# Performance work log

Hardware: AMD Instinct MI355X
Metric: run time of the kernel (lower is better)

The kernel has to match this reference:

```python
"""One inference step (DEPTH layers) of a parallel-branch hybrid decoder, run for a prompt group and a sample group that share the same weights.

Each layer: h = RMSNorm(x); one combined input projection of h whose columns are partitioned into
  branch A (sliding-window GQA, window 128, learned per-head sinks, shared T5 relative bias): q, k, v, SiLU gate
  branch B (RWKV-7 time mixing): token-shifted r, k, v, decay low-rank, in-context-rate low-rank, SiLU gate
  two per-channel sigmoid merge gates (one per branch, width D_MODEL).
Each branch output is multiplied by its SiLU gate, projected to D_MODEL, the two are merged by the sigmoid gates,
one output projection is applied, then a plain residual add. A final RMSNorm follows the stack.

Inputs:
  x_prompt (BATCH, SEQ, D_MODEL), x_sample (DEC_BATCH, DEC_SEQ, D_MODEL)
  cache_k_win, cache_v_win (DEPTH, DEC_BATCH, WINDOW, A_KV_HEADS, HEAD_DIM)   last WINDOW key / value rows
  state_wkv (DEPTH, DEC_BATCH, B_HEADS, HEAD_DIM, HEAD_DIM)                    RWKV-7 matrix state [value, key]
  state_shift (DEPTH, DEC_BATCH, SHIFT_W)                                       last projected token-shift row
  weights (see setup_inputs).
Returns the tuple
  (y_prompt (BATCH, SEQ, D_MODEL), y_sample (DEC_BATCH, DEC_SEQ, D_MODEL),
   prompt_k_win (DEPTH, BATCH, WINDOW, A_KV_HEADS, HEAD_DIM), prompt_v_win (same),
   prompt_wkv (DEPTH, BATCH, B_HEADS, HEAD_DIM, HEAD_DIM), prompt_shift (DEPTH, BATCH, SHIFT_W),
   sample_k_win (DEPTH, DEC_BATCH, WINDOW, A_KV_HEADS, HEAD_DIM), sample_v_win (same),
   sample_wkv (DEPTH, DEC_BATCH, B_HEADS, HEAD_DIM, HEAD_DIM), sample_shift (DEPTH, DEC_BATCH, SHIFT_W)).
"""
import math
import jax, jax.numpy as jnp
from jax import lax

D_MODEL = 1024
BATCH = 8
SEQ = 4096
DEPTH = 1
DEC_BATCH = 128
DEC_SEQ = 8
PAST_LEN = 16384

HEAD_DIM = 64
A_HEADS = 16
A_KV_HEADS = 4
A_GROUP = A_HEADS // A_KV_HEADS
A_WIDTH = A_HEADS * HEAD_DIM
KV_WIDTH = A_KV_HEADS * HEAD_DIM
WINDOW = 128
BLOCK = WINDOW
ATTN_SCALE = HEAD_DIM ** -0.5
N_BUCKETS = 32
MAX_DISTANCE = 128
B_HEADS = 16
B_WIDTH = B_HEADS * HEAD_DIM
DECAY_LORA = 64
A_LORA = 64
SHIFT_W = 3 * B_WIDTH + DECAY_LORA + A_LORA
GN_EPS = 64e-5
NORM_EPS = 1e-6
IN_SIZES = (A_WIDTH, KV_WIDTH, KV_WIDTH, A_WIDTH, SHIFT_W, B_WIDTH, D_MODEL, D_MODEL)
IN_COLS = 2 * A_WIDTH + 2 * KV_WIDTH + SHIFT_W + B_WIDTH + 2 * D_MODEL
SHIFT_SIZES = (B_WIDTH, B_WIDTH, B_WIDTH, DECAY_LORA, A_LORA)


def _split(p, sizes):
    out, start = [], 0
    for n in sizes:
        out.append(p[..., start:start + n])
        start += n
    return out


def rmsnorm(x, g):
    xf = x.astype(jnp.float32)
    y = xf * lax.rsqrt(jnp.mean(xf * xf, axis=-1, keepdims=True) + NORM_EPS)
    return (y * g.astype(jnp.float32)).astype(x.dtype)


def t5_bucket(dist):
    max_exact = N_BUCKETS // 2
    d = jnp.maximum(dist, 1).astype(jnp.float32)
    large = max_exact + (jnp.log(d / max_exact) / math.log(MAX_DISTANCE / max_exact)
                         * (N_BUCKETS - max_exact)).astype(jnp.int32)
    large = jnp.minimum(large, N_BUCKETS - 1)
    return jnp.where(dist < max_exact, dist, large)


def window_bias(rel_bias, q_pos, k_pos):
    dist = q_pos[:, None] - k_pos[None, :]
    valid = (dist >= 0) & (dist <= WINDOW)
    bias = rel_bias.astype(jnp.float32)[t5_bucket(jnp.maximum(dist, 0))]
    bias = jnp.moveaxis(bias, -1, 0).reshape(A_KV_HEADS, A_GROUP, q_pos.shape[0], k_pos.shape[0])
    return bias, valid


def sink_softmax(s, sinks):
    sk = sinks.astype(jnp.float32)[..., None]
    m = jnp.maximum(jnp.max(s, axis=-1), sk)
    p = jnp.exp(s - m[..., None])
    denom = jnp.sum(p, axis=-1) + jnp.exp(sk - m)
    return p / denom[..., None]


def swa_banded(q, k, v, rel_bias, sinks):
    Bn, T = q.shape[0], q.shape[1]
    nb = T // BLOCK
    qb = q.reshape(Bn, nb, BLOCK, A_KV_HEADS, A_GROUP, HEAD_DIM)
    kb = k.reshape(Bn, nb, BLOCK, A_KV_HEADS, HEAD_DIM)
    vb = v.reshape(Bn, nb, BLOCK, A_KV_HEADS, HEAD_DIM)
    kband = jnp.concatenate([jnp.concatenate([jnp.zeros_like(kb[:, :1]), kb[:, :-1]], 1), kb], 2)
    vband = jnp.concatenate([jnp.concatenate([jnp.zeros_like(vb[:, :1]), vb[:, :-1]], 1), vb], 2)
    k_pos = jnp.arange(2 * BLOCK)
    bias, valid = window_bias(rel_bias, BLOCK + jnp.arange(BLOCK), k_pos)
    no_prev = (jnp.arange(nb)[:, None, None] == 0) & (k_pos[None, None, :] < BLOCK)
    valid_b = valid[None] & ~no_prev

    def one_sequence(args):
        qs, ks, vs = args
        s = jnp.einsum('nqhgd,nkhd->nhgqk', qs, ks, preferred_element_type=jnp.float32) * ATTN_SCALE + bias
        s = jnp.where(valid_b[:, None, None], s, -jnp.inf)
        p = sink_softmax(s, sinks)
        return jnp.einsum('nhgqk,nkhd->nqhgd', p.astype(vs.dtype), vs)

    o = lax.map(one_sequence, (qb, kband, vband))
    return o.reshape(Bn, T, A_WIDTH)


def swa_with_buffer(q, k, v, k_buf, v_buf, rel_bias, sinks):
    Bn, S = q.shape[0], q.shape[1]
    L = k_buf.shape[1]
    kc = jnp.concatenate([k_buf.astype(k.dtype), k], 1)
    vc = jnp.concatenate([v_buf.astype(v.dtype), v], 1)
    bias, valid = window_bias(rel_bias, L + jnp.arange(S), jnp.arange(L + S))
    s = jnp.einsum('bqhgd,bkhd->bhgqk', q, kc, preferred_element_type=jnp.float32) * ATTN_SCALE + bias
    s = jnp.where(valid, s, -jnp.inf)
    p = sink_softmax(s, sinks)
    o = jnp.einsum('bhgqk,bkhd->bqhgd', p.astype(vc.dtype), vc)
    return o.reshape(Bn, S, A_WIDTH), kc[:, S:], vc[:, S:]


def wkv_scan(r, w, k, v, a, b, S0):
    xs = tuple(jnp.moveaxis(t, 1, 0) for t in (r, w, k, v, a, b))

    def step(S, inp):
        rt, wt, kt, vt, at, bt = inp
        sa = jnp.einsum('bhvk,bhk->bhv', S, at)
        S = S * wt[:, :, None, :] + sa[..., None] * bt[:, :, None, :] + vt[..., None] * kt[:, :, None, :]
        return S, jnp.einsum('bhvk,bhk->bhv', S, rt)

    S_T, ys = lax.scan(step, S0.astype(jnp.float32), xs)
    return jnp.moveaxis(ys, 0, 1), S_T


def rwkv_time_mix(ps, shift0, wkv0, mu, w0, w2, a0, a2, k_k, k_a, r_k, lnx_g, lnx_b):
    Bn, T, _ = ps.shape
    prev = jnp.concatenate([shift0[:, None].astype(ps.dtype), ps[:, :-1]], 1)
    z = ps + (prev - ps) * mu
    r, k, v, wl, al = _split(z, SHIFT_SIZES)
    w_raw = -jax.nn.softplus(-(w0 + jnp.tanh(wl) @ w2)) - 0.5
    decay = jnp.exp(-jnp.exp(w_raw.astype(jnp.float32)))
    a = jax.nn.sigmoid((a0 + al @ a2).astype(jnp.float32))

    def heads(t):
        return t.reshape(Bn, T, B_HEADS, HEAD_DIM).astype(jnp.float32)

    r, k, v, a, decay = heads(r), heads(k), heads(v), heads(a), heads(decay)
    kk = k * k_k.reshape(B_HEADS, HEAD_DIM).astype(jnp.float32)
    kk = kk / jnp.maximum(jnp.sqrt(jnp.sum(kk * kk, axis=-1, keepdims=True)), 1e-12)
    k = k * (1.0 + (a - 1.0) * k_a.reshape(B_HEADS, HEAD_DIM).astype(jnp.float32))
    y, wkv_T = wkv_scan(r, decay, k, v, -kk, kk * a, wkv0)
    mean = jnp.mean(y, axis=-1, keepdims=True)
    var = jnp.mean(jnp.square(y - mean), axis=-1, keepdims=True)
    y = (y - mean) * lax.rsqrt(var + GN_EPS) * lnx_g.reshape(B_HEADS, HEAD_DIM).astype(jnp.float32) \
        + lnx_b.reshape(B_HEADS, HEAD_DIM).astype(jnp.float32)
    y = y + jnp.sum(r * k * r_k.astype(jnp.float32), axis=-1, keepdims=True) * v
    return y.reshape(Bn, T, B_WIDTH).astype(ps.dtype), wkv_T


def mixer_layer(x, k_buf, v_buf, wkv0, shift0, rel_bias, norm_g, w_in, sinks, mu, w0, w2, a0, a2,
                k_k, k_a, r_k, lnx_g, lnx_b, w_out_a, w_out_b, w_o):
    Bn, T, _ = x.shape
    h = rmsnorm(x, norm_g)
    p = jnp.einsum('btd,dc->btc', h, w_in)
    q, k, v, ga, ps, gb, ma, mb = _split(p, IN_SIZES)
    q = q.reshape(Bn, T, A_KV_HEADS, A_GROUP, HEAD_DIM)
    k = k.reshape(Bn, T, A_KV_HEADS, HEAD_DIM)
    v = v.reshape(Bn, T, A_KV_HEADS, HEAD_DIM)
    sinks_g = sinks.reshape(A_KV_HEADS, A_GROUP)
    if k_buf is None:
        o = swa_banded(q, k, v, rel_bias, sinks_g)
        keep = min(WINDOW, T)
        new_k, new_v = k[:, T - keep:], v[:, T - keep:]
        shift0 = jnp.zeros((Bn, SHIFT_W), ps.dtype)
        wkv0 = jnp.zeros((Bn, B_HEADS, HEAD_DIM, HEAD_DIM), jnp.float32)
    else:
        o, new_k, new_v = swa_with_buffer(q, k, v, k_buf, v_buf, rel_bias, sinks_g)
    ya = jnp.einsum('btc,cd->btd', o * jax.nn.silu(ga), w_out_a)
    yb_raw, wkv_T = rwkv_time_mix(ps, shift0, wkv0, mu, w0, w2, a0, a2, k_k, k_a, r_k, lnx_g, lnx_b)
    yb = jnp.einsum('btc,cd->btd', yb_raw * jax.nn.silu(gb), w_out_b)
    merged = jax.nn.sigmoid(ma) * ya + jax.nn.sigmoid(mb) * yb
    out = x + jnp.einsum('btd,de->bte', merged, w_o)
    return out, new_k, new_v, wkv_T, ps[:, -1]


def setup_inputs(seed: int = 0) -> dict:
    key = jax.random.key(seed)
    ks = jax.random.split(key, 24)

    def nrm(k, shape, scale):
        return jax.random.normal(k, shape, jnp.float32) * scale

    win = min(WINDOW, PAST_LEN)
    return {
        "x_prompt": nrm(ks[0], (BATCH, SEQ, D_MODEL), 1.0),
        "x_sample": nrm(ks[1], (DEC_BATCH, DEC_SEQ, D_MODEL), 1.0),
        "cache_k_win": nrm(ks[2], (DEPTH, DEC_BATCH, win, A_KV_HEADS, HEAD_DIM), 1.0),
        "cache_v_win": nrm(ks[3], (DEPTH, DEC_BATCH, win, A_KV_HEADS, HEAD_DIM), 1.0),
        "state_wkv": nrm(ks[4], (DEPTH, DEC_BATCH, B_HEADS, HEAD_DIM, HEAD_DIM), 0.3),
        "state_shift": nrm(ks[5], (DEPTH, DEC_BATCH, SHIFT_W), 1.0),
        "rel_bias": nrm(ks[6], (N_BUCKETS, A_HEADS), 0.3),
        "norm_g": 1.0 + nrm(ks[7], (DEPTH, D_MODEL), 0.02),
        "w_in": nrm(ks[8], (DEPTH, D_MODEL, IN_COLS), D_MODEL ** -0.5),
        "attn_sinks": nrm(ks[9], (DEPTH, A_HEADS), 0.5),
        "shift_mu": jax.random.uniform(ks[10], (DEPTH, SHIFT_W), jnp.float32),
        "rwkv_w0": jax.random.uniform(ks[11], (DEPTH, B_WIDTH), jnp.float32, -4.0, 1.0),
        "rwkv_w2": nrm(ks[12], (DEPTH, DECAY_LORA, B_WIDTH), 0.1 * DECAY_LORA ** -0.5),
        "rwkv_a0": nrm(ks[13], (DEPTH, B_WIDTH), 0.3),
        "rwkv_a2": nrm(ks[14], (DEPTH, A_LORA, B_WIDTH), 0.1 * A_LORA ** -0.5),
        "rwkv_k_k": 0.85 + nrm(ks[15], (DEPTH, B_WIDTH), 0.05),
        "rwkv_k_a": 1.0 + nrm(ks[16], (DEPTH, B_WIDTH), 0.05),
        "rwkv_r_k": nrm(ks[17], (DEPTH, B_HEADS, HEAD_DIM), 0.1),
        "lnx_g": 1.0 + nrm(ks[18], (DEPTH, B_WIDTH), 0.02),
        "lnx_b": nrm(ks[19], (DEPTH, B_WIDTH), 0.02),
        "w_out_a": nrm(ks[20], (DEPTH, A_WIDTH, D_MODEL), A_WIDTH ** -0.5),
        "w_out_b": nrm(ks[21], (DEPTH, B_WIDTH, D_MODEL), B_WIDTH ** -0.5),
        "w_o": nrm(ks[22], (DEPTH, D_MODEL, D_MODEL), D_MODEL ** -0.5),
        "final_g": 1.0 + nrm(ks[23], (D_MODEL,), 0.02),
    }


def reference(x_prompt, x_sample, cache_k_win, cache_v_win, state_wkv, state_shift, rel_bias, norm_g,
              w_in, attn_sinks, shift_mu, rwkv_w0, rwkv_w2, rwkv_a0, rwkv_a2, rwkv_k_k, rwkv_k_a,
              rwkv_r_k, lnx_g, lnx_b, w_out_a, w_out_b, w_o, final_g):
    hp, hs = x_prompt, x_sample
    pk, pv, pw, psh, sk, sv, sw, ssh = [], [], [], [], [], [], [], []
    for l in range(DEPTH):
        lw = (norm_g[l], w_in[l], attn_sinks[l], shift_mu[l], rwkv_w0[l], rwkv_w2[l], rwkv_a0[l],
              rwkv_a2[l], rwkv_k_k[l], rwkv_k_a[l], rwkv_r_k[l], lnx_g[l], lnx_b[l],
              w_out_a[l], w_out_b[l], w_o[l])
        hp, k1, v1, s1, t1 = mixer_layer(hp, None, None, None, None, rel_bias, *lw)
        hs, k2, v2, s2, t2 = mixer_layer(hs, cache_k_win[l], cache_v_win[l], state_wkv[l],
                                         state_shift[l], rel_bias, *lw)
        pk.append(k1); pv.append(v1); pw.append(s1); psh.append(t1)
        sk.append(k2); sv.append(v2); sw.append(s2); ssh.append(t2)
    y_prompt = rmsnorm(hp, final_g)
    y_sample = rmsnorm(hs, final_g)
    prompt_k_win, prompt_v_win = jnp.stack(pk), jnp.stack(pv)
    prompt_wkv, prompt_shift = jnp.stack(pw), jnp.stack(psh)
    sample_k_win, sample_v_win = jnp.stack(sk), jnp.stack(sv)
    sample_wkv, sample_shift = jnp.stack(sw), jnp.stack(ssh)
    return (y_prompt, y_sample, prompt_k_win, prompt_v_win, prompt_wkv, prompt_shift,
            sample_k_win, sample_v_win, sample_wkv, sample_shift)
```

## Files before the change

### kernel.hip

```cpp
#include <hip/hip_runtime.h>
#include <cstdio>
#include <cstdint>
#include <cmath>
namespace pg8 {
#define PG8_LAS __attribute__((address_space(3)))
typedef unsigned short bf16_t;
typedef short bf16x8 __attribute__((ext_vector_type(8)));
typedef float f32x4 __attribute__((ext_vector_type(4)));
typedef unsigned u32x4 __attribute__((ext_vector_type(4)));
constexpr int BM = 256, BK = 64, HALF = 128, HTB = HALF * BK * 2  , STAGE_BYTES = 8 * HTB, NXCD = 8, WGM = 8;

__host__ __device__ __forceinline__ int lds_byte(int r, int c) { const int st = (r >> 4) * 2 + (c >> 5), rr = r & 15, cc = c & 31, ob = rr * 64 + cc * 2; return st * 1024 + (ob ^ (((ob >> 9) & 1) << 5)); }
__host__ __device__ __forceinline__ void stage_rc(int b, int& R, int& C) { const int st = b / 1024, sb = b % 1024, swz = sb ^ (((sb >> 9) & 1) << 5); R = (st >> 1) * 16 + swz / 64; C = (st & 1) * 32 + (swz % 64) / 2; }
__host__ __device__ __forceinline__ int perm32(int rho) { const int n = rho >> 4, i = rho & 15; return 8 * (i >> 2) + 4 * n + (i & 3); }

struct Unit { int pm, pn; };
struct Gemm { const bf16_t* A; const bf16_t* Bt; int M, N, K; };

struct StaticOrder {
    int nM, nN, nwg, G, c;
    __host__ __device__ void init(int M, int N, int G_, int c_) { nM = M / BM; nN = N / BM; nwg = nM * nN; G = G_; c = c_; }
    __host__ __device__ bool next(int i, Unit& u) const {
        const long L = (long)i * G + c; if (L >= nwg) return false;
        int wgid = (int)L; { const int q = nwg / NXCD, r = nwg % NXCD, xcd = wgid % NXCD, off = wgid / NXCD; wgid = (xcd < r ? xcd * (q + 1) : r * (q + 1) + (xcd - r) * q) + off; }
        const int nig = WGM * nN, gid = wgid / nig, fm = gid * WGM, gsz = (nM - fm) < WGM ? (nM - fm) : WGM;
        u.pm = fm + ((wgid % nig) % gsz); u.pn = (wgid % nig) / gsz; return true;
    }
    __device__ __forceinline__ void a_ready(const Unit&) const {}
    __device__ __forceinline__ void done(const Unit&) const {}
};

__device__ __forceinline__ unsigned cvt_pk_bf16(float lo, float hi) { unsigned r; asm volatile("v_cvt_pk_bf16_f32 %0, %1, %2" : "=v"(r) : "v"(lo), "v"(hi)); return r; }
typedef float f32x2 __attribute__((ext_vector_type(2)));
template <class Epi, class Sched, bool ALIGN_EPI = false, bool SP2 = false>
__device__ __forceinline__ void gemm_phase(PG8_LAS unsigned char* lds, const Gemm g, const Sched& S, const Epi& E) {
    const int tid = threadIdx.x, wid = __builtin_amdgcn_readfirstlane(tid >> 6), lane = tid & 63, wr = wid >> 2, wc = wid & 3, fr = lane & 15, fq = lane >> 4;
    const int K = g.K, nt = K / BK;
    unsigned voffA[2], voffB[2];
#pragma unroll
    for (int i = 0; i < 2; ++i) { int R, C; stage_rc(tid * 16 + i * 8192, R, C); const int Rb = Epi::PERM ? ((R & ~31) + perm32(R & 31)) : R;
        voffA[i] = (unsigned)(R * K + C) * 2u; voffB[i] = (unsigned)(Rb * K + C) * 2u; }
    const size_t kstep = (size_t)(BK * 2);
    const size_t hstep = (size_t)HALF * K * 2;
    const size_t tstep = 2 * hstep;
    const unsigned ldsw = (unsigned)wid * 1024u;
    const int aoff = lds_byte(wr * 64 + fr, fq * 8), boff = lds_byte(wc * 32 + fr, fq * 8);
#define PG8_SA(b, h) (((b) * 2 + (h)) * HTB)
#define PG8_SB(b, h) ((4 + (b) * 2 + (h)) * HTB)
#define PG8_STAGE(bufoff, gbase, voff) do { _Pragma("unroll") for (int _i = 0; _i < 2; ++_i) \
        __builtin_amdgcn_global_load_lds((const unsigned*)((const char*)(gbase) + (voff)[_i]), (PG8_LAS unsigned*)(lds + (bufoff) + ldsw + _i * 8192), 16, 0, 0); } while (0)
#define PG8_LDA(dst, b, h) do { _Pragma("unroll") for (int m = 0; m < 4; ++m) _Pragma("unroll") for (int k = 0; k < 2; ++k) dst[m][k] = *(const PG8_LAS bf16x8*)(lds + PG8_SA(b, h) + aoff + m * 2048 + k * 1024); } while (0)
#define PG8_LDB(dst, b, h) do { _Pragma("unroll") for (int n = 0; n < 2; ++n) _Pragma("unroll") for (int k = 0; k < 2; ++k) dst[n][k] = *(const PG8_LAS bf16x8*)(lds + PG8_SB(b, h) + boff + n * 2048 + k * 1024); } while (0)
#define PG8_MMA(ai, bj, At, Bt) do { __builtin_amdgcn_s_setprio(1); _Pragma("unroll") for (int m = 0; m < 4; ++m) _Pragma("unroll") for (int n = 0; n < 2; ++n) _Pragma("unroll") for (int k = 0; k < 2; ++k) \
        acc[ai][bj][m][n] = __builtin_amdgcn_mfma_f32_16x16x32_bf16(Bt[n][k], At[m][k], acc[ai][bj][m][n], 0, 0, 0); __builtin_amdgcn_s_setprio(0); } while (0)
#define PG8_WAIT_V(n) asm volatile("s_waitcnt vmcnt(" #n ")" ::: "memory")
#define PG8_WAIT_L(n) asm volatile("s_waitcnt lgkmcnt(" #n ")" ::: "memory")
#define PG8_BAR __builtin_amdgcn_s_barrier()
#define PG8_SCHED __builtin_amdgcn_sched_barrier(0)
    Unit cur, nxt; int ui = 0;
    if (!S.next(0, cur)) return;
    f32x4 acc[2][2][4][2];
#pragma unroll
    for (int a = 0; a < 2; ++a)
#pragma unroll
        for (int b = 0; b < 2; ++b)
#pragma unroll
            for (int m = 0; m < 4; ++m)
#pragma unroll
                for (int n = 0; n < 2; ++n) acc[a][b][m][n] = (f32x4){0.f, 0.f, 0.f, 0.f};
    bf16x8 At[4][2], B0[2][2], B1[2][2];
    const char* cA = (const char*)g.A + (size_t)cur.pm * tstep; const char* cB = (const char*)g.Bt + (size_t)cur.pn * tstep;
    S.a_ready(cur);
    if constexpr (SP2) {
        PG8_STAGE(PG8_SB(0, 0), cB, voffB); PG8_STAGE(PG8_SB(0, 1), cB + hstep, voffB); PG8_STAGE(PG8_SA(0, 0), cA, voffA); PG8_STAGE(PG8_SA(0, 1), cA + hstep, voffA);
        if (wr == 1) PG8_BAR;
        PG8_WAIT_V(2); PG8_BAR;
        PG8_STAGE(PG8_SB(1, 0), cB + kstep, voffB); PG8_STAGE(PG8_SA(1, 0), cA + kstep, voffA); PG8_STAGE(PG8_SB(1, 1), cB + hstep + kstep, voffB);
        PG8_WAIT_V(6); PG8_BAR;
    } else {
        PG8_STAGE(PG8_SB(0, 0), cB, voffB); PG8_STAGE(PG8_SA(0, 0), cA, voffA); PG8_STAGE(PG8_SB(0, 1), cB + hstep, voffB); PG8_STAGE(PG8_SA(0, 1), cA + hstep, voffA);
        if (wr == 1) PG8_BAR;
        PG8_WAIT_V(4); PG8_BAR;
        PG8_STAGE(PG8_SB(1, 0), cB + kstep, voffB); PG8_STAGE(PG8_SA(1, 0), cA + kstep, voffA); PG8_STAGE(PG8_SB(1, 1), cB + hstep + kstep, voffB);
        PG8_WAIT_V(6); PG8_BAR;
    }
    for (;;) {
        const bool has_next = S.next(ui + 1, nxt);
        const char* nA = has_next ? (const char*)g.A + (size_t)nxt.pm * tstep : cA; const char* nB = has_next ? (const char*)g.Bt + (size_t)nxt.pn * tstep : cB;
        for (int t = 0; t < nt; t += 2) {
            const bool last = (t == nt - 2);
            const char* a1 = cA + (size_t)(t + 1) * kstep;
            const char* a2 = last ? nA : cA + (size_t)(t + 2) * kstep; const char* b2 = last ? nB : cB + (size_t)(t + 2) * kstep;
            const char* a3 = a2 + kstep; const char* b3 = b2 + kstep;
            if (last && has_next) S.a_ready(nxt);
            if constexpr (SP2) {
            PG8_LDB(B0, 0, 0); PG8_LDB(B1, 0, 1); PG8_SCHED; PG8_LDA(At, 0, 0); PG8_STAGE(PG8_SA(1, 1), a1 + hstep, voffA);
            PG8_WAIT_V(8); PG8_WAIT_L(0); PG8_BAR; PG8_MMA(0, 0, At, B0); PG8_MMA(0, 1, At, B1); PG8_BAR; PG8_SCHED;
            PG8_LDA(At, 0, 1); PG8_STAGE(PG8_SB(0, 0), b2, voffB); PG8_STAGE(PG8_SB(0, 1), b2 + hstep, voffB); PG8_STAGE(PG8_SA(0, 0), a2, voffA);
            PG8_WAIT_V(8); PG8_WAIT_L(0); PG8_BAR; PG8_MMA(1, 0, At, B0); PG8_MMA(1, 1, At, B1); PG8_BAR; PG8_SCHED;
            PG8_LDB(B0, 1, 0); PG8_LDB(B1, 1, 1); PG8_SCHED; PG8_LDA(At, 1, 0); PG8_STAGE(PG8_SA(0, 1), a2 + hstep, voffA);
            PG8_WAIT_V(8); PG8_WAIT_L(0); PG8_BAR; PG8_MMA(0, 0, At, B0); PG8_MMA(0, 1, At, B1); PG8_BAR; PG8_SCHED;
            PG8_LDA(At, 1, 1); PG8_STAGE(PG8_SB(1, 0), b3, voffB); PG8_STAGE(PG8_SB(1, 1), b3 + hstep, voffB); PG8_STAGE(PG8_SA(1, 0), a3, voffA);
            PG8_WAIT_V(8); PG8_WAIT_L(0); PG8_BAR; PG8_MMA(1, 0, At, B0); PG8_MMA(1, 1, At, B1); PG8_BAR; PG8_SCHED;
            } else {
            PG8_LDB(B0, 0, 0); PG8_SCHED; PG8_LDA(At, 0, 0); PG8_STAGE(PG8_SA(1, 1), a1 + hstep, voffA);
            PG8_WAIT_L(8); PG8_BAR; PG8_WAIT_L(0); PG8_MMA(0, 0, At, B0); PG8_BAR; PG8_SCHED;
            PG8_LDB(B1, 0, 1); PG8_STAGE(PG8_SB(0, 0), b2, voffB);
            PG8_BAR; PG8_WAIT_L(0); PG8_MMA(0, 1, At, B1); PG8_BAR;
            PG8_LDA(At, 0, 1); PG8_STAGE(PG8_SA(0, 0), a2, voffA);
            PG8_BAR; PG8_WAIT_L(0); PG8_MMA(1, 0, At, B0); PG8_BAR; PG8_SCHED;
            PG8_STAGE(PG8_SB(0, 1), b2 + hstep, voffB);
            PG8_WAIT_V(6); PG8_BAR; PG8_MMA(1, 1, At, B1); PG8_BAR;
            PG8_LDB(B0, 1, 0); PG8_SCHED; PG8_LDA(At, 1, 0); PG8_STAGE(PG8_SA(0, 1), a2 + hstep, voffA);
            PG8_WAIT_L(8); PG8_BAR; PG8_WAIT_L(0); PG8_MMA(0, 0, At, B0); PG8_BAR; PG8_SCHED;
            PG8_LDB(B1, 1, 1); PG8_STAGE(PG8_SB(1, 0), b3, voffB);
            PG8_BAR; PG8_WAIT_L(0); PG8_MMA(0, 1, At, B1); PG8_BAR;
            PG8_LDA(At, 1, 1); PG8_STAGE(PG8_SA(1, 0), a3, voffA);
            PG8_BAR; PG8_WAIT_L(0); PG8_MMA(1, 0, At, B0); PG8_BAR; PG8_SCHED;
            PG8_STAGE(PG8_SB(1, 1), b3 + hstep, voffB);
            PG8_WAIT_V(6); PG8_BAR; PG8_MMA(1, 1, At, B1); PG8_BAR;
            }
        }
        if constexpr (ALIGN_EPI) { if (wr == 0) PG8_BAR; }
        if constexpr (!Epi::AFTER_DRAIN) { E(acc, cur, wr, wc, fr, fq); S.done(cur); }
        if (!has_next) break;
#pragma unroll
        for (int a = 0; a < 2; ++a)
#pragma unroll
            for (int b = 0; b < 2; ++b)
#pragma unroll
                for (int m = 0; m < 4; ++m)
#pragma unroll
                    for (int n = 0; n < 2; ++n) acc[a][b][m][n] = (f32x4){0.f, 0.f, 0.f, 0.f};
        cur = nxt; cA = nA; cB = nB; ++ui;
        if constexpr (ALIGN_EPI) { if (wr == 1) PG8_BAR; }
    }
    PG8_WAIT_V(0);
    if constexpr (!ALIGN_EPI) { if (wr == 0) PG8_BAR; }
    PG8_BAR;
    if constexpr (Epi::AFTER_DRAIN) { E.fused(acc, cur, wr, wc, fr, fq, lds, wid, lane); S.done(cur); }
#undef PG8_SA
#undef PG8_SB
#undef PG8_STAGE
#undef PG8_LDA
#undef PG8_LDB
#undef PG8_MMA
#undef PG8_WAIT_V
#undef PG8_WAIT_L
#undef PG8_BAR
#undef PG8_SCHED
}
}

constexpr int DM = 1024, NBATCH = 8, SEQ = 4096, DECB = 128, DECS = 8;
constexpr int MP = NBATCH * SEQ, MS = DECB * DECS, MT = MP + MS;
constexpr int HD = 64, NH = 16, NKV = 4, WIN = 128, KVW = 256;
constexpr int SHW = 3200, INC = 8832;
constexpr int N1A = 2560, N1B = 6400, N1 = N1A + N1B;
constexpr float NORM_EPS = 1e-6f, GN_EPS = 64e-5f;

constexpr size_t O_Y = 0;
constexpr size_t O_PKW = (size_t)MT * DM;
constexpr size_t O_PVW = O_PKW + (size_t)NBATCH * WIN * KVW;
constexpr size_t O_PWKV = O_PVW + (size_t)NBATCH * WIN * KVW;
constexpr size_t O_PSH = O_PWKV + (size_t)NBATCH * NH * HD * HD;
constexpr size_t O_SKW = O_PSH + (size_t)NBATCH * SHW;
constexpr size_t O_SVW = O_SKW + (size_t)DECB * WIN * KVW;
constexpr size_t O_SWKV = O_SVW + (size_t)DECB * WIN * KVW;
constexpr size_t O_SSH = O_SWKV + (size_t)DECB * NH * HD * HD;
constexpr size_t O_END = O_SSH + (size_t)DECB * SHW;
static_assert(O_END == 52864000, "output size");

constexpr size_t MiB = 1u << 20;
constexpr size_t WS_CTL = 0, CTL_ZERO_BYTES = 1 * MiB;
constexpr size_t WS_SS = 512 * 1024;
constexpr size_t WS_ZROW = 900 * 1024;
constexpr size_t WS_SROW = 1 * MiB;
constexpr size_t WS_W1T = 2 * MiB;
constexpr size_t WS_WAT = 20 * MiB, WS_WBT = 22 * MiB, WS_WOT = 24 * MiB;
constexpr size_t WS_XN = 26 * MiB;
constexpr size_t WS_Q = 92 * MiB;
constexpr size_t WS_K = 158 * MiB;
constexpr size_t WS_V = WS_K + (size_t)MT * KVW * 2;
constexpr size_t WS_GA = 191 * MiB;
constexpr size_t WS_PS = 257 * MiB;
constexpr size_t WS_RING = 464 * MiB;
constexpr size_t WS_END = 512 * MiB;
static_assert(WS_W1T + (size_t)N1 * DM * 2 <= WS_WAT && WS_V + (size_t)MT * KVW * 2 <= WS_GA && WS_PS + (size_t)MT * SHW * 2 <= WS_END, "ws map");

constexpr int CW_BAR = 4096;

constexpr int RING_BYTES = 131072;
constexpr int LDSCTL_OFF = RING_BYTES, MISC_OFF = LDSCTL_OFF + 320, SMALL_OFF = LDSCTL_OFF + 1024;
constexpr int LDS_BYTES = 163840;
constexpr int NWAVES = 8, NTHR = 512;

#define GAS __attribute__((address_space(1)))
#define LAS __attribute__((address_space(3)))
typedef unsigned short bf16;
typedef unsigned v4u __attribute__((ext_vector_type(4)));
typedef unsigned v2u __attribute__((ext_vector_type(2)));
typedef float f32x4 __attribute__((ext_vector_type(4)));
typedef float f32x16 __attribute__((ext_vector_type(16)));
typedef short bf16x8 __attribute__((ext_vector_type(8)));
typedef GAS unsigned gu32;
#define RLX_AGENT __ATOMIC_RELAXED, __HIP_MEMORY_SCOPE_AGENT
#define LDS_WAIT() asm volatile("s_waitcnt lgkmcnt(0)" ::: "memory")
#define VM_WAIT() asm volatile("s_waitcnt vmcnt(0)" ::: "memory")
__device__ __forceinline__ unsigned f2bf(float f) { unsigned u = __builtin_bit_cast(unsigned, f); return (u + 0x7fffu + ((u >> 16) & 1u)) >> 16; }
__device__ __forceinline__ unsigned pk2(float lo, float hi) { return f2bf(lo) | (f2bf(hi) << 16); }
__device__ __forceinline__ float bflo(unsigned u) { return __builtin_bit_cast(float, u << 16); }
__device__ __forceinline__ float bfhi(unsigned u) { return __builtin_bit_cast(float, u & 0xffff0000u); }
__device__ __forceinline__ float sigmoidf_(float x) { return __builtin_amdgcn_rcpf(1.0f + __expf(-x)); }

#define XB_TMO      128
#define XB_XCNT(j)  (256  + 64 * (j))
#define XB_XSUB(j)  (1280 + 64 * (j))
#define XB_XGEN(j)  (2304 + 64 * (j))
#define XB_TOP      3328
#define XB_TOPGEN   3392
#define XCD_BAR_WORDS 3456
#define XB_SPIN_CAP (1u << 23)
__device__ __forceinline__ unsigned xb_ld(unsigned* p)              { return __hip_atomic_load(p, __ATOMIC_RELAXED, __HIP_MEMORY_SCOPE_AGENT); }
__device__ __forceinline__ unsigned xb_add(unsigned* p, unsigned v) { return __hip_atomic_fetch_add(p, v, __ATOMIC_RELAXED, __HIP_MEMORY_SCOPE_AGENT); }
__device__ __forceinline__ unsigned xb_xcc_id() { return (unsigned)__builtin_amdgcn_s_getreg((3 << 11) | 20) & 0xFu; }
#define XB_SPIN(cond, bar) do { unsigned _sp = 0; while (cond) { __builtin_amdgcn_s_sleep(1); \
    if ((++_sp & 255u) == 0u) { if (xb_ld(&(bar)[XB_TMO])) break; if (_sp > XB_SPIN_CAP) { atomicAdd(&(bar)[XB_TMO], 1u); break; } } } } while (0)
struct XcdBarrier { unsigned* bar; unsigned x; volatile LAS unsigned* st; };
__device__ __forceinline__ XcdBarrier xcd_barrier_post(unsigned* bar, volatile LAS unsigned* st) {
    XcdBarrier b; b.bar = bar; b.x = xb_xcc_id(); b.st = st;
    if (threadIdx.x == 0) (void)xb_add(&bar[XB_XCNT(b.x)], 1u);
    return b;
}
__device__ __forceinline__ void xcd_barrier_complete(unsigned* bar, unsigned x, unsigned& nloc, unsigned& nx) {
    const unsigned G = gridDim.x * gridDim.y * gridDim.z;
    unsigned sum, cnt, mine, sp = 0u;
    for (;;) {
        sum = 0u; cnt = 0u; mine = 0u;
#pragma unroll
        for (unsigned j = 0; j < 16; ++j) { const unsigned c = xb_ld(&bar[XB_XCNT(j)]); sum += c; cnt += (c > 0u) ? 1u : 0u; mine = (j == x) ? c : mine; }
        if (sum == G) break;
        __builtin_amdgcn_s_sleep(1);
        if ((++sp & 255u) == 0u) { if (xb_ld(&bar[XB_TMO])) break; if (sp > XB_SPIN_CAP) { atomicAdd(&bar[XB_TMO], 1u); break; } }
    }
    nloc = mine > 0u ? mine : 1u; nx = cnt > 0u ? cnt : 1u;
}
__device__ __forceinline__ void xcd_barrier(const XcdBarrier& b) {
    asm volatile("s_waitcnt vmcnt(0)" ::: "memory");
    __syncthreads();
    if (threadIdx.x == 0) {
        unsigned* bar = b.bar;
        __builtin_amdgcn_s_waitcnt(0);
        unsigned nloc = b.st[0], nx = b.st[1];
        if (nloc == 0u) { xcd_barrier_complete(bar, b.x, nloc, nx); b.st[0] = nloc; b.st[1] = nx; }
        const unsigned old = xb_add(&bar[XB_XSUB(b.x)], 1u);
        const unsigned gen = old / nloc;
        if (old + 1u == (gen + 1u) * nloc) {
            __builtin_amdgcn_fence(__ATOMIC_RELEASE, "agent");
            asm volatile("s_waitcnt vmcnt(0)" ::: "memory");
            const unsigned og = xb_add(&bar[XB_TOP], 1u);
            const unsigned tg = og / nx;
            if (og + 1u == (tg + 1u) * nx) xb_add(&bar[XB_TOPGEN], 1u);
            else XB_SPIN(xb_ld(&bar[XB_TOPGEN]) == tg, bar);
            __builtin_amdgcn_fence(__ATOMIC_ACQUIRE, "agent");
            xb_add(&bar[XB_XGEN(b.x)], 1u);
            asm volatile("s_waitcnt vmcnt(0)" ::: "memory");
        } else {
            XB_SPIN(xb_ld(&bar[XB_XGEN(b.x)]) == gen, bar);
            __builtin_amdgcn_fence(__ATOMIC_ACQUIRE, "agent");
            asm volatile("s_waitcnt vmcnt(0)" ::: "memory");
        }
    }
    __syncthreads();
}

struct Args { const float* in[24]; float* out; unsigned char* ws; int ph_lo, ph_hi; };
static_assert(sizeof(Args) == 24 * 8 + 8 + 8 + 8, "no padding");
struct Frame {
    LAS unsigned char* lds;
    int wave, G, vcu;
    float* out; unsigned char* ws;
};
__device__ __forceinline__ int lane_id() { return (int)__builtin_amdgcn_mbcnt_hi(~0u, __builtin_amdgcn_mbcnt_lo(~0u, 0u)); }
enum { I_XP = 0, I_XS, I_CK, I_CV, I_SWKV, I_SSHIFT, I_RELB, I_NORMG, I_WIN, I_SINK, I_MU, I_W0, I_W2, I_A0, I_A2, I_KK, I_KA, I_RK, I_LNG, I_LNB, I_WOA, I_WOB, I_WO, I_FING };

__device__ __forceinline__ float wave_sum(float v) {
#pragma unroll
    for (int o = 1; o < 64; o <<= 1) v += __shfl_xor(v, o);
    return v;
}

__device__ __forceinline__ void p0_transpose_item(const float* W, int ldw, int srccol0, int K, bf16* WT, int dstrow0, LAS float* scr, int kb, int lane) {
    const int k0 = 64 * kb;
    if (srccol0 >= 0) {
#pragma unroll 8
        for (int i = 0; i < 32; ++i) { const int kk = 2 * i + (lane >> 5); scr[kk * 33 + (lane & 31)] = W[(size_t)(k0 + kk) * ldw + srccol0 + (lane & 31)]; }
    }
    LDS_WAIT(); asm volatile("" ::: "memory");
    const int c = lane & 7;
#pragma unroll
    for (int j = 0; j < 4; ++j) { const int n = (lane >> 3) + 8 * j; const LAS float* s = scr + (8 * c) * 33 + n;
        v4u o = (v4u){0u, 0u, 0u, 0u};
        if (srccol0 >= 0) { o.x = pk2(s[0 * 33], s[1 * 33]); o.y = pk2(s[2 * 33], s[3 * 33]); o.z = pk2(s[4 * 33], s[5 * 33]); o.w = pk2(s[6 * 33], s[7 * 33]); }
        *(GAS v4u*)(WT + (size_t)(dstrow0 + n) * K + k0 + 8 * c) = o; }
    LDS_WAIT(); asm volatile("" ::: "memory");
}
__device__ __forceinline__ void rms_row_to_bf16(const float* xrow, const float* g, bf16* orow, int lane) {
    const GAS f32x4* xr = (const GAS f32x4*)xrow + lane; const GAS f32x4* gr = (const GAS f32x4*)g + lane;
    f32x4 v[4]; float s = 0.f;
#pragma unroll
    for (int j = 0; j < 4; ++j) { v[j] = xr[64 * j]; s += (v[j].x * v[j].x + v[j].y * v[j].y) + (v[j].z * v[j].z + v[j].w * v[j].w); }
    const float sc = 1.0f / sqrtf(wave_sum(s) * (1.f / DM) + NORM_EPS);
    GAS v2u* o8 = (GAS v2u*)orow + lane;
#pragma unroll
    for (int j = 0; j < 4; ++j) { const f32x4 gv = gr[64 * j]; v2u o; o.x = pk2(v[j].x * sc * gv.x, v[j].y * sc * gv.y); o.y = pk2(v[j].z * sc * gv.z, v[j].w * sc * gv.w); o8[64 * j] = o; }
}
__device__ __forceinline__ void p0_prologue(const Frame& F, const Args& AR) {
    const int lane = lane_id();
    LAS float* scr = (LAS float*)(F.lds + F.wave * 16384);
    const int gw = F.vcu * NWAVES + F.wave, NGW = F.G * NWAVES;
    constexpr int I_1 = 16 * (N1 / 32), I_S = 16 * 32, NITEMS = I_1 + 3 * I_S;
    bf16* W1T = (bf16*)(F.ws + WS_W1T);
    for (int it = gw; it < NITEMS; it += NGW) {
        int r = it;
        if (r < I_1) { const int kb = r / (N1 / 32), nb = r % (N1 / 32), n0 = 32 * nb;
            const int src = n0 < 5760 ? n0 : (n0 < 5888 ? -1 : n0 - 128);
            p0_transpose_item(AR.in[I_WIN], INC, src, DM, W1T, n0, scr, kb, lane); continue; }
        r -= I_1;
        const int which = r / I_S; r -= which * I_S;
        const float* W = which == 0 ? AR.in[I_WOA] : (which == 1 ? AR.in[I_WOB] : AR.in[I_WO]);
        bf16* WT = (bf16*)(F.ws + (which == 0 ? WS_WAT : (which == 1 ? WS_WBT : WS_WOT)));
        p0_transpose_item(W, DM, 32 * (r % 32), DM, WT, 32 * (r % 32), scr, r / 32, lane);
    }
    { bf16* SR = (bf16*)(F.ws + WS_SROW); const float* ss = AR.in[I_SSHIFT];
      for (int i = gw * 64 + lane; i < DECB * SHW / 4; i += NGW * 64) { const f32x4 v = *(const f32x4*)(ss + (size_t)i * 4); v2u w; w.x = pk2(v.x, v.y); w.y = pk2(v.z, v.w); *(v2u*)(SR + (size_t)i * 4) = w; } }
    bf16* XN = (bf16*)(F.ws + WS_XN);
    for (int m = gw; m < MT; m += NGW) {
        const float* xr = m < MP ? AR.in[I_XP] + (size_t)m * DM : AR.in[I_XS] + (size_t)(m - MP) * DM;
        rms_row_to_bf16(xr, AR.in[I_NORMG], XN + (size_t)m * DM, lane);
    }
}

struct EpiG1 {
    static constexpr bool PERM = true, AFTER_DRAIN = false;
    int part; unsigned char* ws; float* out; int pn_off;
    __device__ __forceinline__ void operator()(const f32x4 (&acc)[2][2][4][2], const pg8::Unit& u, int wr, int wc, int fr, int fq) const {
        bf16* dst; int ld, act = 0, valid = 256, side = 0;
        const int pn = u.pn + pn_off;
        if (part == 0) {
            if (pn < 4) { dst = (bf16*)(ws + WS_Q) + pn * 256; ld = DM; }
            else if (pn == 4) { dst = (bf16*)(ws + WS_K); ld = KVW; side = 1; }
            else if (pn == 5) { dst = (bf16*)(ws + WS_V); ld = KVW; side = 2; }
            else { dst = (bf16*)(ws + WS_GA) + (pn - 6) * 256; ld = DM; act = 1; }
        } else {
            if (pn < 13) { dst = (bf16*)(ws + WS_PS) + pn * 256; ld = SHW; side = 3; if (pn == 12) valid = 128; }
            else if (pn < 17) { dst = (bf16*)(ws + WS_GA) + (pn - 13) * 256; ld = DM; act = 1; }
            else if (pn < 21) { dst = (bf16*)out + (pn - 17) * 256; ld = DM; act = 2; }
            else { dst = (bf16*)out + (size_t)MT * DM + (pn - 21) * 256; ld = DM; act = 2; }
        }
        const int rt0 = wr * 64 + fr, cit0 = wc * 32 + 8 * fq;
#pragma unroll
        for (int ai = 0; ai < 2; ++ai)
#pragma unroll
            for (int m = 0; m < 4; ++m) { bf16* rowp = dst + (size_t)(u.pm * 256 + rt0 + ai * 128 + m * 16) * ld + cit0;
#pragma unroll
                for (int bj = 0; bj < 2; ++bj) { if (bj * 128 >= valid) continue;
                    f32x4 v0 = acc[ai][bj][m][0], v1 = acc[ai][bj][m][1];
                    if (act) {
#pragma unroll
                        for (int e = 0; e < 4; ++e) { const float s0 = sigmoidf_(v0[e]), s1 = sigmoidf_(v1[e]); v0[e] = act == 1 ? v0[e] * s0 : s0; v1[e] = act == 1 ? v1[e] * s1 : s1; }
                    }
                    pg8::u32x4 w; w.x = pg8::cvt_pk_bf16(v0[0], v0[1]); w.y = pg8::cvt_pk_bf16(v0[2], v0[3]); w.z = pg8::cvt_pk_bf16(v1[0], v1[1]); w.w = pg8::cvt_pk_bf16(v1[2], v1[3]);
                    *(pg8::u32x4*)(rowp + bj * 128) = w; } }
        int r0 = rt0, c0 = cit0;
        if (side) asm volatile("" : "+v"(r0), "+v"(c0));
        if (side == 1 || side == 2) {
            if (u.pm < 128) {
                if ((u.pm & 15) == 15) { float* base = out + (side == 1 ? O_PKW : O_PVW) + (size_t)(u.pm >> 4) * WIN * KVW;
#pragma unroll
                    for (int m = 0; m < 4; ++m) { float* rp = base + (size_t)(r0 + m * 16) * KVW + c0;
#pragma unroll
                        for (int bj = 0; bj < 2; ++bj)
#pragma unroll
                            for (int n = 0; n < 2; ++n) *(f32x4*)(rp + bj * 128 + 4 * n) = acc[1][bj][m][n]; } }
            } else { float* base = out + (side == 1 ? O_SKW : O_SVW);
#pragma unroll
                for (int ai = 0; ai < 2; ++ai)
#pragma unroll
                    for (int m = 0; m < 4; ++m) { const int rs = (u.pm - 128) * 256 + r0 + ai * 128 + m * 16; float* rp = base + ((size_t)(rs >> 3) * WIN + 120 + (rs & 7)) * KVW + c0;
#pragma unroll
                        for (int bj = 0; bj < 2; ++bj)
#pragma unroll
                            for (int n = 0; n < 2; ++n) *(f32x4*)(rp + bj * 128 + 4 * n) = acc[ai][bj][m][n]; }
            }
        } else if (side == 3) {
            if (u.pm < 128) {
                if ((u.pm & 15) == 15 && wr == 1 && fr == 15) { float* rp = out + O_PSH + (size_t)(u.pm >> 4) * SHW + pn * 256 + c0;
#pragma unroll
                    for (int bj = 0; bj < 2; ++bj) { if (bj * 128 >= valid) continue;
#pragma unroll
                        for (int n = 0; n < 2; ++n) *(f32x4*)(rp + bj * 128 + 4 * n) = acc[1][bj][3][n]; } }
            } else if ((fr & 7) == 7) {
#pragma unroll
                for (int ai = 0; ai < 2; ++ai)
#pragma unroll
                    for (int m = 0; m < 4; ++m) { const int rs = (u.pm - 128) * 256 + r0 + ai * 128 + m * 16; float* rp = out + O_SSH + (size_t)(rs >> 3) * SHW + pn * 256 + c0;
#pragma unroll
                        for (int bj = 0; bj < 2; ++bj) { if (bj * 128 >= valid) continue;
#pragma unroll
                            for (int n = 0; n < 2; ++n) *(f32x4*)(rp + bj * 128 + 4 * n) = acc[ai][bj][m][n]; } }
            }
        }
    }
};
struct EpiGate {
    static constexpr bool PERM = true, AFTER_DRAIN = false;
    int mode; const bf16* gate; const bf16* tin; bf16* dst;
    __device__ __forceinline__ void operator()(const f32x4 (&acc)[2][2][4][2], const pg8::Unit& u, int wr, int wc, int fr, int fq) const {
        const int rt0 = u.pm * 256 + wr * 64 + fr, c0 = u.pn * 256 + wc * 32 + 8 * fq;
#pragma unroll
        for (int ai = 0; ai < 2; ++ai)
#pragma unroll
            for (int m = 0; m < 4; ++m) { const size_t ro = (size_t)(rt0 + ai * 128 + m * 16) * DM + c0;
#pragma unroll
                for (int bj = 0; bj < 2; ++bj) {
                    const v4u g = *(const v4u*)(gate + ro + bj * 128);
                    f32x4 v0 = acc[ai][bj][m][0], v1 = acc[ai][bj][m][1];
                    v0[0] *= bflo(g.x); v0[1] *= bfhi(g.x); v0[2] *= bflo(g.y); v0[3] *= bfhi(g.y); v1[0] *= bflo(g.z); v1[1] *= bfhi(g.z); v1[2] *= bflo(g.w); v1[3] *= bfhi(g.w);
                    if (mode == 1) { const v4u t = *(const v4u*)(tin + ro + bj * 128);
                        v0[0] += bflo(t.x); v0[1] += bfhi(t.x); v0[2] += bflo(t.y); v0[3] += bfhi(t.y); v1[0] += bflo(t.z); v1[1] += bfhi(t.z); v1[2] += bflo(t.w); v1[3] += bfhi(t.w); }
                    pg8::u32x4 w; w.x = pg8::cvt_pk_bf16(v0[0], v0[1]); w.y = pg8::cvt_pk_bf16(v0[2], v0[3]); w.z = pg8::cvt_pk_bf16(v1[0], v1[1]); w.w = pg8::cvt_pk_bf16(v1[2], v1[3]);
                    *(pg8::u32x4*)(dst + ro + bj * 128) = w; } }
    }
};
struct EpiOut {
    static constexpr bool PERM = false, AFTER_DRAIN = false;
    const float* xp; const float* xs; float* out; float* ss;
    __device__ __forceinline__ void operator()(const f32x4 (&acc)[2][2][4][2], const pg8::Unit& u, int wr, int wc, int fr, int fq) const {
        const int rt0 = u.pm * 256 + wr * 64 + fr, c0 = u.pn * 256 + wc * 32 + 4 * fq;
#pragma unroll
        for (int ai = 0; ai < 2; ++ai)
#pragma unroll
            for (int m = 0; m < 4; ++m) { const int row = rt0 + ai * 128 + m * 16;
                const float* xr = (row < MP ? xp + (size_t)row * DM : xs + (size_t)(row - MP) * DM) + c0; float* orow = out + (size_t)row * DM + c0; float s = 0.f;
#pragma unroll
                for (int bj = 0; bj < 2; ++bj)
#pragma unroll
                    for (int n = 0; n < 2; ++n) { const f32x4 xv = *(const f32x4*)(xr + bj * 128 + n * 16); const f32x4 o = xv + acc[ai][bj][m][n];
                        *(f32x4*)(orow + bj * 128 + n * 16) = o; s += (o[0] * o[0] + o[1] * o[1]) + (o[2] * o[2] + o[3] * o[3]); }
                s += __shfl_xor(s, 16); s += __shfl_xor(s, 32);
                if (fq == 0) atomicAdd(ss + row, s); }
    }
};

__device__ const unsigned char T5B[132] = {0, 1, 2, 3, 4, 5, 6, 7, 8, 9, 10, 11, 12, 13, 14, 15, 16, 16, 16, 17, 17, 18, 18, 18, 19, 19, 19, 20, 20, 20, 20, 21, 21, 21, 21, 22, 22, 22, 22, 22, 23, 23, 23, 23, 23, 23, 24, 24, 24, 24, 24, 24, 25, 25, 25, 25, 25, 25, 25, 26, 26, 26, 26, 26, 26, 26, 26, 27, 27, 27, 27, 27, 27, 27, 27, 27, 27, 28, 28, 28, 28, 28, 28, 28, 28, 28, 28, 29, 29, 29, 29, 29, 29, 29, 29, 29, 29, 29, 29, 30, 30, 30, 30, 30, 30, 30, 30, 30, 30, 30, 30, 30, 30, 31, 31, 31, 31, 31, 31, 31, 31, 31, 31, 31, 31, 31, 31, 31, 31, 31, 31, 31};
constexpr int AT_KP = 144, AT_VP = 520, AT_VT_OFF = 256 * AT_KP, AT_BT_OFF = AT_VT_OFF + 64 * AT_VP;
__device__ __forceinline__ int crow(int r, int hi) { return (r & 3) + 8 * (r >> 2) + 4 * hi; }

template <int MODE>
__device__ __forceinline__ void attn_task(const Frame& F, const Args& AR, bf16* OB_, int b, int kvh, int n, int g_, int i) {
    LAS unsigned char* KL = F.lds; LAS unsigned char* VT = F.lds + AT_VT_OFF; LAS float* BT = (LAS float*)(F.lds + AT_BT_OFF);
    const int lane = lane_id(), q = lane & 31, hi = lane >> 5;
    int g, mq, dq;
    if (MODE == 0) { g = g_; mq = b * SEQ + n * 128 + 32 * i + q; dq = 128 + q; }
    else { g = q >> 3; mq = MP + b * DECS + (q & 7); dq = 128 + (q & 7); }
    const int h = kvh * 4 + g;
    bf16* QO = (bf16*)(F.ws + WS_Q); const bf16* GA = (const bf16*)(F.ws + WS_GA);
    bf16x8 qf[4];
    { const bf16* qp = QO + (size_t)mq * DM + h * HD + 8 * hi;
#pragma unroll
      for (int s = 0; s < 4; ++s) qf[s] = *(const bf16x8*)(qp + 16 * s); }
    const int kt0 = MODE == 0 ? i : 0;
    f32x16 sc[5];
    const float sink = AR.in[I_SINK][h];
    const LAS float* bt = BT + g * 192 + 32 + dq - 4 * hi;
    float mx = sink;
#pragma unroll
    for (int t = 0; t < 5; ++t) { const LAS unsigned char* kp = KL + (32 * (kt0 + t) + q) * AT_KP + 16 * hi; f32x16 a = {0.f, 0.f, 0.f, 0.f, 0.f, 0.f, 0.f, 0.f, 0.f, 0.f, 0.f, 0.f, 0.f, 0.f, 0.f, 0.f};
#pragma unroll
        for (int s = 0; s < 4; ++s) { const bf16x8 kf = *(const LAS bf16x8*)(kp + 32 * s); a = __builtin_amdgcn_mfma_f32_32x32x16_bf16(kf, qf[s], a, 0, 0, 0); }
        const bool dead = (MODE == 0) && n == 0 && (i + t) < 4;
#pragma unroll
        for (int r = 0; r < 16; ++r) { const int kb0 = 32 * t + (r & 3) + 8 * (r >> 2);
            float sv = a[r] * 0.125f + bt[-kb0]; sv = dead ? -INFINITY : sv; a[r] = sv; mx = fmaxf(mx, sv); }
        sc[t] = a;
        __builtin_amdgcn_sched_barrier(0); }
    mx = fmaxf(mx, __shfl_xor(mx, 32));
    float sum = 0.f;
#pragma unroll
    for (int t = 0; t < 5; ++t)
#pragma unroll
        for (int r = 0; r < 16; ++r) { const float p = __expf(sc[t][r] - mx); sum += p; sc[t][r] = p; }
    sum += __shfl_xor(sum, 32); sum += __expf(sink - mx);
    const float inv = 1.0f / sum;
    f32x16 o[2];
#pragma unroll
    for (int d = 0; d < 2; ++d) o[d] = (f32x16){0.f, 0.f, 0.f, 0.f, 0.f, 0.f, 0.f, 0.f, 0.f, 0.f, 0.f, 0.f, 0.f, 0.f, 0.f, 0.f};
#pragma unroll
    for (int t = 0; t < 5; ++t)
#pragma unroll
        for (int s2 = 0; s2 < 2; ++s2) {
            v4u pw; pw.x = pk2(sc[t][8 * s2 + 0], sc[t][8 * s2 + 1]); pw.y = pk2(sc[t][8 * s2 + 2], sc[t][8 * s2 + 3]); pw.z = pk2(sc[t][8 * s2 + 4], sc[t][8 * s2 + 5]); pw.w = pk2(sc[t][8 * s2 + 6], sc[t][8 * s2 + 7]);
            const bf16x8 pb = __builtin_bit_cast(bf16x8, pw);
#pragma unroll
            for (int d = 0; d < 2; ++d) { const LAS unsigned char* vp = VT + (32 * d + q) * AT_VP + (32 * (kt0 + t) + 16 * s2 + 4 * hi) * 2;
                const v2u lo = *(const LAS v2u*)vp, hi2 = *(const LAS v2u*)(vp + 16);
                v4u aw; aw.x = lo.x; aw.y = lo.y; aw.z = hi2.x; aw.w = hi2.y;
                o[d] = __builtin_amdgcn_mfma_f32_32x32x16_bf16(__builtin_bit_cast(bf16x8, aw), pb, o[d], 0, 0, 0); }
            __builtin_amdgcn_sched_barrier(0); }
    bf16* op = OB_ + (size_t)mq * DM + h * HD; const bf16* gp = GA + (size_t)mq * DM + h * HD;
#pragma unroll
    for (int d = 0; d < 2; ++d)
#pragma unroll
        for (int rq = 0; rq < 4; ++rq) { const int dv0 = 32 * d + 8 * rq + 4 * hi; const v2u gv = *(const v2u*)(gp + dv0);
            v2u w; w.x = pk2(o[d][4 * rq + 0] * inv * bflo(gv.x), o[d][4 * rq + 1] * inv * bfhi(gv.x)); w.y = pk2(o[d][4 * rq + 2] * inv * bflo(gv.y), o[d][4 * rq + 3] * inv * bfhi(gv.y));
            *(v2u*)(op + dv0) = w; }
}

__device__ __forceinline__ void attn_unit(const Frame& F, const Args& AR, int unit, bf16* OB_) {
    LAS unsigned char* KL = F.lds; LAS unsigned char* VT = F.lds + AT_VT_OFF; LAS float* BT = (LAS float*)(F.lds + AT_BT_OFF);
    const bf16* Kb = (const bf16*)(F.ws + WS_K); const bf16* Vb = (const bf16*)(F.ws + WS_V);
    const int tid = F.wave * 64 + lane_id();
    __syncthreads();
    int b, kvh, n = 0;
    const bool sample = unit >= 1024;
    if (!sample) {
        kvh = unit & 3; n = (unit >> 2) & 31; b = unit >> 7;
        const int t0 = (n - 1) * 128;
#pragma unroll
        for (int it = 0; it < 4; ++it) { const int c = it * NTHR + tid, key = c >> 3, part = c & 7, tok = t0 + key; v4u val = (v4u){0u, 0u, 0u, 0u};
            if (tok >= 0) val = *(const v4u*)(Kb + (size_t)(b * SEQ + tok) * KVW + kvh * HD + part * 8);
            *(LAS v4u*)(KL + key * AT_KP + part * 16) = val; }
#pragma unroll
        for (int it = 0; it < 4; ++it) { const int c = it * NTHR + tid, key = c & 255, part = c >> 8, tok = t0 + key; v4u val = (v4u){0u, 0u, 0u, 0u};
            if (tok >= 0) val = *(const v4u*)(Vb + (size_t)(b * SEQ + tok) * KVW + kvh * HD + part * 8);
            LAS bf16* vt = (LAS bf16*)(VT + (part * 8) * AT_VP + key * 2);
            vt[0 * (AT_VP / 2)] = (bf16)val.x; vt[1 * (AT_VP / 2)] = (bf16)(val.x >> 16); vt[2 * (AT_VP / 2)] = (bf16)val.y; vt[3 * (AT_VP / 2)] = (bf16)(val.y >> 16);
            vt[4 * (AT_VP / 2)] = (bf16)val.z; vt[5 * (AT_VP / 2)] = (bf16)(val.z >> 16); vt[6 * (AT_VP / 2)] = (bf16)val.w; vt[7 * (AT_VP / 2)] = (bf16)(val.w >> 16); }
    } else {
        const int su = unit - 1024; kvh = su & 3; b = su >> 2;
        for (int c = tid; c < 160 * 8; c += NTHR) {
            { const int key = c >> 3, part = c & 7; v4u val = (v4u){0u, 0u, 0u, 0u};
              if (key < 128) { const float* src = AR.in[I_CK] + ((size_t)(b * WIN + key) * NKV + kvh) * HD + part * 8; const f32x4 a = *(const f32x4*)src, bb = *(const f32x4*)(src + 4);
                  val.x = pk2(a.x, a.y); val.y = pk2(a.z, a.w); val.z = pk2(bb.x, bb.y); val.w = pk2(bb.z, bb.w);
                  if (key >= 8) { float* d = F.out + O_SKW + ((size_t)(b * WIN + key - 8) * NKV + kvh) * HD + part * 8; *(f32x4*)d = a; *(f32x4*)(d + 4) = bb; } }
              else if (key < 136) val = *(const v4u*)(Kb + (size_t)(MP + b * DECS + key - 128) * KVW + kvh * HD + part * 8);
              *(LAS v4u*)(KL + key * AT_KP + part * 16) = val; }
            { const int key = c % 160, part = c / 160; v4u val = (v4u){0u, 0u, 0u, 0u};
              if (key < 128) { const float* src = AR.in[I_CV] + ((size_t)(b * WIN + key) * NKV + kvh) * HD + part * 8; const f32x4 a = *(const f32x4*)src, bb = *(const f32x4*)(src + 4);
                  val.x = pk2(a.x, a.y); val.y = pk2(a.z, a.w); val.z = pk2(bb.x, bb.y); val.w = pk2(bb.z, bb.w);
                  if (key >= 8) { float* d = F.out + O_SVW + ((size_t)(b * WIN + key - 8) * NKV + kvh) * HD + part * 8; *(f32x4*)d = a; *(f32x4*)(d + 4) = bb; } }
              else if (key < 136) val = *(const v4u*)(Vb + (size_t)(MP + b * DECS + key - 128) * KVW + kvh * HD + part * 8);
              LAS bf16* vt = (LAS bf16*)(VT + (part * 8) * AT_VP + key * 2);
              vt[0 * (AT_VP / 2)] = (bf16)val.x; vt[1 * (AT_VP / 2)] = (bf16)(val.x >> 16); vt[2 * (AT_VP / 2)] = (bf16)val.y; vt[3 * (AT_VP / 2)] = (bf16)(val.y >> 16);
              vt[4 * (AT_VP / 2)] = (bf16)val.z; vt[5 * (AT_VP / 2)] = (bf16)(val.z >> 16); vt[6 * (AT_VP / 2)] = (bf16)val.w; vt[7 * (AT_VP / 2)] = (bf16)(val.w >> 16); }
        }
    }
    for (int idx = tid; idx < 4 * 192; idx += NTHR) { const int g = idx / 192, d = idx - g * 192 - 32; BT[idx] = (d >= 0 && d <= 128) ? AR.in[I_RELB][(int)T5B[d] * NH + kvh * 4 + g] : -INFINITY; }
    __syncthreads();
    if (!sample) { for (int task = F.wave; task < 16; task += NWAVES) attn_task<0>(F, AR, OB_, b, kvh, n, task >> 2, task & 3); }
    else if (F.wave == 0) attn_task<1>(F, AR, OB_, b, kvh, 0, 0, 0);
}

namespace s3 {
constexpr int P68 = 136, P36 = 72;
constexpr int W2T = 0, A2T = W2T + 64 * P68, PAR = A2T + 64 * P68, YT = PAR + 12 * 256  , XCH = YT + 2 * 4608  , GCRK = XCH + 1280  , SCR = GCRK + 12 * 384;
constexpr int RM0 = 0, RM1 = 2304, IMGV = 4608, IMG2 = 9216, SCRW = 13824;
constexpr int END = SCR + 6 * SCRW;
static_assert(END <= RING_BYTES && (YT % 16) == 0 && (SCR % 16) == 0, "scan LDS map");
constexpr int R_R2 = 0, R_Y02 = 4096, R_G = 8192, R_H = 16384, R_V = 24576, R_GC = 28672, R_RK = 28928, R_SIZE = 29184, RING = 12;
constexpr size_t RING_BYTES_WG = (size_t)RING * R_SIZE;
static_assert(128 * RING_BYTES_WG <= 48 * MiB && 64 * RING_BYTES_WG <= 33 * MiB, "record rings: prompt workgroups at WS_RING, sample workgroups in the K/V region");
}
typedef float f32x2_t __attribute__((ext_vector_type(2))); typedef __bf16 bf16x2_t __attribute__((ext_vector_type(2)));
__device__ __forceinline__ unsigned cvtpk(float lo, float hi) { f32x2_t v = {lo, hi}; bf16x2_t b = __builtin_convertvector(v, bf16x2_t); return __builtin_bit_cast(unsigned, b); }
__device__ __forceinline__ bf16x8 frag_nat(LAS const unsigned char* base, int pitch, int row, int col0) {
    LAS const unsigned char* p = base + row * pitch + col0 * 2; const v2u a = *(LAS const v2u*)p, b = *(LAS const v2u*)(p + 8);
    v4u w; w.x = a.x; w.y = a.y; w.z = b.x; w.w = b.y; return __builtin_bit_cast(bf16x8, w); }
__device__ __forceinline__ bf16x8 frag_perm(LAS const unsigned char* base, int pitch, int row, int c0, int hi) {
    LAS const unsigned char* p = base + row * pitch + (c0 + 4 * hi) * 2; const v2u a = *(LAS const v2u*)p, b = *(LAS const v2u*)(p + 16);
    v4u w; w.x = a.x; w.y = a.y; w.z = b.x; w.w = b.y; return __builtin_bit_cast(bf16x8, w); }
__device__ __forceinline__ bf16x8 pk8(const f32x16& x, int s) {
    v4u w; w.x = cvtpk(x[8 * s + 0], x[8 * s + 1]); w.y = cvtpk(x[8 * s + 2], x[8 * s + 3]); w.z = cvtpk(x[8 * s + 4], x[8 * s + 5]); w.w = cvtpk(x[8 * s + 6], x[8 * s + 7]); return __builtin_bit_cast(bf16x8, w); }
__device__ __forceinline__ bf16x8 pk8f(const float* x) { v4u w; w.x = cvtpk(x[0], x[1]); w.y = cvtpk(x[2], x[3]); w.z = cvtpk(x[4], x[5]); w.w = cvtpk(x[6], x[7]); return __builtin_bit_cast(bf16x8, w); }
__device__ __forceinline__ void store_rm(LAS unsigned char* base, int pitch, const f32x16& x, int q, int hi) {
#pragma unroll
    for (int r = 0; r < 16; r += 2) { const unsigned w = cvtpk(x[r], x[r + 1]);
        *(LAS bf16*)(base + crow(r, hi) * pitch + 2 * q) = (bf16)w; *(LAS bf16*)(base + crow(r + 1, hi) * pitch + 2 * q) = (bf16)(w >> 16); }
}
__device__ __forceinline__ void store16bf(unsigned char* p, const f32x16& x) {
    v4u a, b; a.x = cvtpk(x[0], x[1]); a.y = cvtpk(x[2], x[3]); a.z = cvtpk(x[4], x[5]); a.w = cvtpk(x[6], x[7]); b.x = cvtpk(x[8], x[9]); b.y = cvtpk(x[10], x[11]); b.z = cvtpk(x[12], x[13]); b.w = cvtpk(x[14], x[15]);
    *(v4u*)p = a; *(v4u*)(p + 16) = b; }
__device__ __forceinline__ f32x16 load16bf(const unsigned char* p) {
    const v4u a = *(const v4u*)p, b = *(const v4u*)(p + 16);
    return (f32x16){bflo(a.x), bfhi(a.x), bflo(a.y), bfhi(a.y), bflo(a.z), bfhi(a.z), bflo(a.w), bfhi(a.w), bflo(b.x), bfhi(b.x), bflo(b.y), bfhi(b.y), bflo(b.z), bfhi(b.z), bflo(b.w), bfhi(b.w)}; }
#define MFMA32(a, b, c) __builtin_amdgcn_mfma_f32_32x32x16_bf16((a), (b), (c), 0, 0, 0)
#define ZERO16 ((f32x16){0.f, 0.f, 0.f, 0.f, 0.f, 0.f, 0.f, 0.f, 0.f, 0.f, 0.f, 0.f, 0.f, 0.f, 0.f, 0.f})
#define DPPV(x, ctrl, rowmask) __builtin_bit_cast(float, __builtin_amdgcn_update_dpp(0, __builtin_bit_cast(int, (x)), (ctrl), (rowmask), 0xF, true))
__device__ __forceinline__ float tanh_fast(float x) { return 1.0f - 2.0f * __builtin_amdgcn_rcpf(__expf(2.0f * x) + 1.0f); }
__device__ __forceinline__ float xhalf_sum(float x) { return x + __shfl_xor(x, 32); }

__device__ __forceinline__ void s1_stage(LAS unsigned char* stg, const bf16* PS, size_t row0, const bf16* vrow, int col0, int nrows, int lane) {
    v4u x[5];
#pragma unroll
    for (int i = 0; i < 5; ++i) { const int p = lane + 64 * i; int row = p >> 3; const int piece = p & 7; if (row > nrows) row = nrows;
        const bf16* rp = (row == 0 && vrow) ? vrow : PS + (row0 + row - 1) * SHW;
        if (i < 4 || lane < 8) x[i] = *(const v4u*)(rp + col0 + piece * 8); }
#pragma unroll
    for (int i = 0; i < 5; ++i) { const int p = lane + 64 * i; const int row = p >> 3, piece = p & 7;
        if (i < 4 || lane < 8) { LAS unsigned char* d = stg + row * 136 + piece * 16; *(LAS v2u*)d = (v2u){x[i].x, x[i].y}; *(LAS v2u*)(d + 8) = (v2u){x[i].z, x[i].w}; } }
}
__device__ __forceinline__ f32x4 s1_z4(LAS const unsigned char* stg, int t, int off, f32x4 mu, bool act) {
    const v2u cu = *(LAS const v2u*)(stg + (t + 1) * 136 + off), pu = *(LAS const v2u*)(stg + t * 136 + off);
    const f32x4 cur = {bflo(cu.x), bfhi(cu.x), bflo(cu.y), bfhi(cu.y)}, prv = {bflo(pu.x), bfhi(pu.x), bflo(pu.y), bfhi(pu.y)};
    f32x4 z = cur + (prv - cur) * mu;
    if (!act) z = (f32x4){0.f, 0.f, 0.f, 0.f};
    return z;
}

__device__ __forceinline__ void s1_chunk(const Args& AR, LAS unsigned char* L, LAS unsigned char* scr, unsigned char* rec, LAS float* gcrk, const bf16* PS, size_t row0, const bf16* vrow  , int h, int ntok, int lane_) {
    int lane = lane_; asm volatile("" : "+v"(lane));
    const int t = lane & 31, hh = lane >> 5;
    const bool act = t < ntok;
    LAS unsigned char* stg = scr + s3::RM0;
    float lw[32]; unsigned asgp[16];
    {
        bf16x8 TWf[4], ALf[4];
        s1_stage(stg, PS, row0, vrow, 3072, ntok, lane);
#pragma unroll
        for (int s = 0; s < 4; ++s) { const int jb = 16 * s + 8 * hh;
            const f32x4 w0 = s1_z4(stg, t, jb * 2, *(LAS const f32x4*)(L + s3::PAR + 10 * 256 + jb * 4), act), w1 = s1_z4(stg, t, jb * 2 + 8, *(LAS const f32x4*)(L + s3::PAR + 10 * 256 + (jb + 4) * 4), act);
            const float tw[8] = {tanh_fast(w0[0]), tanh_fast(w0[1]), tanh_fast(w0[2]), tanh_fast(w0[3]), tanh_fast(w1[0]), tanh_fast(w1[1]), tanh_fast(w1[2]), tanh_fast(w1[3])};
            TWf[s] = pk8f(tw); }
        __builtin_amdgcn_sched_barrier(0);
        s1_stage(stg, PS, row0, vrow, 3136, ntok, lane);
#pragma unroll
        for (int s = 0; s < 4; ++s) { const int jb = 16 * s + 8 * hh;
            const f32x4 a0 = s1_z4(stg, t, jb * 2, *(LAS const f32x4*)(L + s3::PAR + 11 * 256 + jb * 4), act), a1 = s1_z4(stg, t, jb * 2 + 8, *(LAS const f32x4*)(L + s3::PAR + 11 * 256 + (jb + 4) * 4), act);
            const float al[8] = {a0[0], a0[1], a0[2], a0[3], a1[0], a1[1], a1[2], a1[3]};
            ALf[s] = pk8f(al); }
        __builtin_amdgcn_sched_barrier(0);
        f32x16 uw[2] = {ZERO16, ZERO16}, ua[2] = {ZERO16, ZERO16};
#pragma unroll
        for (int ct = 0; ct < 2; ++ct)
#pragma unroll
            for (int s = 0; s < 4; ++s) { uw[ct] = MFMA32(frag_nat(L + s3::W2T, s3::P68, 32 * ct + t, 16 * s + 8 * hh), TWf[s], uw[ct]);
                                          ua[ct] = MFMA32(frag_nat(L + s3::A2T, s3::P68, 32 * ct + t, 16 * s + 8 * hh), ALf[s], ua[ct]);
                                          if (s & 1) __builtin_amdgcn_sched_barrier(0); }
#pragma unroll
        for (int u = 0; u < 8; ++u) { const int chb = 8 * u + 4 * hh; const f32x4 w0 = *(LAS const f32x4*)(L + s3::PAR + 0 * 256 + chb * 4), a0 = *(LAS const f32x4*)(L + s3::PAR + 1 * 256 + chb * 4);
            float ag[4];
#pragma unroll
            for (int j = 0; j < 4; ++j) { const int sl = 4 * u + j;
                lw[sl] = act ? -0.6065306597126334f * sigmoidf_(uw[sl >> 4][sl & 15] + w0[j]) : 0.f; ag[j] = sigmoidf_(ua[sl >> 4][sl & 15] + a0[j]); }
            asgp[2 * u] = cvtpk(ag[0], ag[1]); asgp[2 * u + 1] = cvtpk(ag[2], ag[3]);
            if (u & 1) __builtin_amdgcn_sched_barrier(0); }
    }
    __builtin_amdgcn_sched_barrier(0);
#define Lc lw
#pragma unroll
    for (int sl = 0; sl < 32; ++sl) { float x = lw[sl];
        x += DPPV(x, 0x111, 0xF); x += DPPV(x, 0x112, 0xF); x += DPPV(x, 0x114, 0xF); x += DPPV(x, 0x118, 0xF);
        x += __builtin_bit_cast(float, __builtin_amdgcn_update_dpp(0, __builtin_bit_cast(int, x), 0x142, 0xA, 0xF, false));
        Lc[sl] = x; }
    __builtin_amdgcn_sched_barrier(0);
    {
        float zv[32]; bf16x8 Vf[4];
        s1_stage(stg, PS, row0, vrow, 2 * 1024 + h * HD, ntok, lane);
#pragma unroll
        for (int u = 0; u < 8; ++u) { const int chb = 8 * u + 4 * hh;
            const f32x4 c = s1_z4(stg, t, chb * 2, *(LAS const f32x4*)(L + s3::PAR + 9 * 256 + chb * 4), act);
#pragma unroll
            for (int j = 0; j < 4; ++j) zv[4 * u + j] = c[j]; }
#pragma unroll
        for (int s = 0; s < 4; ++s) Vf[s] = pk8f(zv + 8 * s);
#pragma unroll
        for (int u = 0; u < 8; ++u)
#pragma unroll
            for (int j = 0; j < 4; j += 2) { const unsigned w = cvtpk(zv[4 * u + j], zv[4 * u + j + 1]);
                *(LAS bf16*)(scr + s3::IMGV + (8 * u + 4 * hh + j) * s3::P36 + 2 * t) = (bf16)w; *(LAS bf16*)(scr + s3::IMGV + (8 * u + 4 * hh + j + 1) * s3::P36 + 2 * t) = (bf16)(w >> 16); }
#pragma unroll
        for (int s = 0; s < 4; ++s) *(bf16x8*)(rec + s3::R_V + (s * 64 + lane) * 16) = Vf[s];
    }
    __builtin_amdgcn_sched_barrier(0);
    float rk = 0.f;
    f32x16 Mab = ZERO16, Mak = ZERO16, Mrk = ZERO16, Mrb = ZERO16;
    {
        unsigned zkp[16]; float ss = 0.f;
        s1_stage(stg, PS, row0, vrow, 1 * 1024 + h * HD, ntok, lane);
#pragma unroll
        for (int u = 0; u < 8; ++u) { const int chb = 8 * u + 4 * hh;
            const f32x4 b = s1_z4(stg, t, chb * 2, *(LAS const f32x4*)(L + s3::PAR + 8 * 256 + chb * 4), act);
            const f32x4 kkw = *(LAS const f32x4*)(L + s3::PAR + 2 * 256 + chb * 4);
#pragma unroll
            for (int j = 0; j < 4; ++j) { const float kk = b[j] * kkw[j]; ss += kk * kk; }
            zkp[2 * u] = cvtpk(b[0], b[1]); zkp[2 * u + 1] = cvtpk(b[2], b[3]); }
        ss = xhalf_sum(ss);
        const float invn = 1.0f / fmaxf(sqrtf(ss), 1e-12f);
        const int last = (lane & 32) | 31;
        __builtin_amdgcn_sched_barrier(0);
        s1_stage(stg, PS, row0, vrow, 0 * 1024 + h * HD, ntok, lane);
#pragma unroll
        for (int s = 0; s < 4; ++s) {
            unsigned aw[4], rw[4], bw[4], kw[4], hw[4];
#pragma unroll
            for (int e = 0; e < 2; ++e) { const int u = 2 * s + e, chb = 8 * u + 4 * hh;
                const f32x4 zr = s1_z4(stg, t, chb * 2, *(LAS const f32x4*)(L + s3::PAR + 7 * 256 + chb * 4), act);
                const f32x4 kkw = *(LAS const f32x4*)(L + s3::PAR + 2 * 256 + chb * 4), kaw = *(LAS const f32x4*)(L + s3::PAR + 3 * 256 + chb * 4), rkw = *(LAS const f32x4*)(L + s3::PAR + 4 * 256 + chb * 4);
                float at[4], rt[4], bt[4], kt[4], bh[4], kh[4];
                const float zk4[4] = {bflo(zkp[2 * u]), bfhi(zkp[2 * u]), bflo(zkp[2 * u + 1]), bfhi(zkp[2 * u + 1])}, as4[4] = {bflo(asgp[2 * u]), bfhi(asgp[2 * u]), bflo(asgp[2 * u + 1]), bfhi(asgp[2 * u + 1])};
#pragma unroll
                for (int j = 0; j < 4; ++j) { const int sl = 4 * u + j;
                    const float lp = __shfl_up(Lc[sl], 1); const float e2 = __expf(Lc[sl]), e1 = __expf(t == 0 ? 0.f : lp), e3 = __builtin_amdgcn_rcpf(e2), gcv = __shfl(e2, last), e4 = gcv * e3;
                    const float kn = zk4[j] * kkw[j] * invn, kp = zk4[j] * (1.0f + (as4[j] - 1.0f) * kaw[j]), bb = kn * as4[j];
                    at[j] = -kn * e1; rt[j] = zr[j] * e2; bt[j] = bb * e3; kt[j] = kp * e3; bh[j] = bb * e4; kh[j] = kp * e4; rk += zr[j] * kp * rkw[j]; }
#pragma unroll
                for (int p = 0; p < 2; ++p) { aw[2 * e + p] = cvtpk(at[2 * p], at[2 * p + 1]); rw[2 * e + p] = cvtpk(rt[2 * p], rt[2 * p + 1]); bw[2 * e + p] = cvtpk(bt[2 * p], bt[2 * p + 1]); kw[2 * e + p] = cvtpk(kt[2 * p], kt[2 * p + 1]); hw[2 * e + p] = cvtpk(bh[2 * p], bh[2 * p + 1]);
                    const unsigned w = cvtpk(kh[2 * p], kh[2 * p + 1]); const int ch = chb + 2 * p;
                    *(LAS bf16*)(scr + s3::IMG2 + ch * s3::P36 + 2 * t) = (bf16)w; *(LAS bf16*)(scr + s3::IMG2 + (ch + 1) * s3::P36 + 2 * t) = (bf16)(w >> 16); } }
            const bf16x8 Af = __builtin_bit_cast(bf16x8, (v4u){aw[0], aw[1], aw[2], aw[3]}), Rf = __builtin_bit_cast(bf16x8, (v4u){rw[0], rw[1], rw[2], rw[3]}), Bf = __builtin_bit_cast(bf16x8, (v4u){bw[0], bw[1], bw[2], bw[3]}), Kf = __builtin_bit_cast(bf16x8, (v4u){kw[0], kw[1], kw[2], kw[3]});
            Mab = MFMA32(Af, Bf, Mab); Mak = MFMA32(Af, Kf, Mak); Mrk = MFMA32(Rf, Kf, Mrk); Mrb = MFMA32(Rf, Bf, Mrb);
            *(bf16x8*)(rec + s3::R_G + 4096 + (s * 64 + lane) * 16) = Af; *(bf16x8*)(rec + s3::R_R2 + (s * 64 + lane) * 16) = Rf; *(v4u*)(rec + s3::R_G + (s * 64 + lane) * 16) = (v4u){hw[0], hw[1], hw[2], hw[3]};
            __builtin_amdgcn_sched_barrier(0);
        }
        rk = xhalf_sum(rk);
        if (hh == 0) gcrk[64 + t] = rk;
        if (t == 31) {
#pragma unroll
            for (int u = 0; u < 8; ++u) *(LAS f32x4*)(gcrk + 8 * u + 4 * hh) = (f32x4){__expf(Lc[4 * u]), __expf(Lc[4 * u + 1]), __expf(Lc[4 * u + 2]), __expf(Lc[4 * u + 3])}; }
    }
#pragma unroll
    for (int r = 0; r < 16; ++r) { const int rr = crow(r, hh); Mab[r] = (t < rr) ? Mab[r] : 0.f; Mak[r] = (t < rr) ? Mak[r] : 0.f; Mrk[r] = (t <= rr) ? Mrk[r] : 0.f; Mrb[r] = (t <= rr) ? Mrb[r] : 0.f; }
#pragma unroll
    for (int kt = 0; kt < 2; ++kt)
#pragma unroll
        for (int vt = 0; vt < 2; ++vt) { f32x16 Hh = ZERO16;
#pragma unroll
            for (int s = 0; s < 2; ++s) Hh = MFMA32(frag_nat(scr + s3::IMG2, s3::P36, 32 * kt + t, 16 * s + 8 * hh), frag_nat(scr + s3::IMGV, s3::P36, 32 * vt + t, 16 * s + 8 * hh), Hh);
            store16bf(rec + s3::R_H + ((kt * 2 + vt) * 64 + lane) * 32, Hh); }
    __builtin_amdgcn_sched_barrier(0);
#define S1_IMG(img, f) do { _Pragma("unroll") for (int s_ = 0; s_ < 4; ++s_) { const v4u w_ = __builtin_bit_cast(v4u, (f)[s_]); _Pragma("unroll") for (int e_ = 0; e_ < 4; ++e_) { const unsigned x_ = e_ == 0 ? w_.x : (e_ == 1 ? w_.y : (e_ == 2 ? w_.z : w_.w)); \
        const int ch_ = 8 * (2 * s_ + (e_ >> 1)) + 4 * hh + 2 * (e_ & 1); *(LAS bf16*)(scr + (img) + ch_ * s3::P36 + 2 * t) = (bf16)x_; *(LAS bf16*)(scr + (img) + (ch_ + 1) * s3::P36 + 2 * t) = (bf16)(x_ >> 16); } } } while (0)
    f32x16 Tm;
    {
        f32x16 Pm = Mab;
        Tm = Pm;
#pragma unroll
        for (int r = 0; r < 16; ++r) Tm[r] += (crow(r, hh) == t) ? 1.0f : 0.0f;
#pragma unroll
        for (int lv = 0; lv < 4; ++lv) {
            store_rm(scr + s3::RM0, s3::P36, Pm, t, hh); store_rm(scr + s3::RM1, s3::P36, Tm, t, hh);
            const bf16x8 p0 = pk8(Pm, 0), p1 = pk8(Pm, 1);
            f32x16 Pn = MFMA32(frag_perm(scr + s3::RM0, s3::P36, t, 0, hh), p0, ZERO16); Pn = MFMA32(frag_perm(scr + s3::RM0, s3::P36, t, 16, hh), p1, Pn);
            const bf16x8 n0 = pk8(Pn, 0), n1 = pk8(Pn, 1);
            Tm = MFMA32(frag_perm(scr + s3::RM1, s3::P36, t, 0, hh), n0, Tm); Tm = MFMA32(frag_perm(scr + s3::RM1, s3::P36, t, 16, hh), n1, Tm);
            Pm = Pn;
        }
        store_rm(scr + s3::RM0, s3::P36, Tm, t, hh);
    }
    f32x16 W1[2];
    asm volatile("s_waitcnt vmcnt(0)" ::: "memory");
    { bf16x8 Atf[4];
#pragma unroll
      for (int s = 0; s < 4; ++s) Atf[s] = *(const bf16x8*)(rec + s3::R_G + 4096 + (s * 64 + lane) * 16);
      S1_IMG(s3::IMG2, Atf); }
#pragma unroll
    for (int nt = 0; nt < 2; ++nt) { W1[nt] = ZERO16;
#pragma unroll
        for (int s = 0; s < 2; ++s) W1[nt] = MFMA32(frag_nat(scr + s3::RM0, s3::P36, t, 16 * s + 8 * hh), frag_nat(scr + s3::IMG2, s3::P36, 32 * nt + t, 16 * s + 8 * hh), W1[nt]); }
    f32x16 W2[2];
    {
        store_rm(scr + s3::RM1, s3::P36, Mak, t, hh);
#pragma unroll
        for (int vt = 0; vt < 2; ++vt) { f32x16 X = ZERO16;
#pragma unroll
            for (int s = 0; s < 2; ++s) X = MFMA32(frag_nat(scr + s3::RM1, s3::P36, t, 16 * s + 8 * hh), frag_nat(scr + s3::IMGV, s3::P36, 32 * vt + t, 16 * s + 8 * hh), X);
            W2[vt] = MFMA32(frag_perm(scr + s3::RM0, s3::P36, t, 0, hh), pk8(X, 0), ZERO16); W2[vt] = MFMA32(frag_perm(scr + s3::RM0, s3::P36, t, 16, hh), pk8(X, 1), W2[vt]); }
    }
    f32x16 Y02[2];
    {
        store_rm(scr + s3::RM1, s3::P36, Mrk, t, hh);
#pragma unroll
        for (int vt = 0; vt < 2; ++vt) { Y02[vt] = ZERO16;
#pragma unroll
            for (int s = 0; s < 2; ++s) Y02[vt] = MFMA32(frag_nat(scr + s3::RM1, s3::P36, t, 16 * s + 8 * hh), frag_nat(scr + s3::IMGV, s3::P36, 32 * vt + t, 16 * s + 8 * hh), Y02[vt]); }
    }
    {
        store_rm(scr + s3::RM1, s3::P36, Mrb, t, hh);
        const bf16x8 mb0 = frag_perm(scr + s3::RM1, s3::P36, t, 0, hh), mb1 = frag_perm(scr + s3::RM1, s3::P36, t, 16, hh);
#pragma unroll
        for (int vt = 0; vt < 2; ++vt) { Y02[vt] = MFMA32(mb0, pk8(W2[vt], 0), Y02[vt]); Y02[vt] = MFMA32(mb1, pk8(W2[vt], 1), Y02[vt]);
            store16bf(rec + s3::R_Y02 + (vt * 64 + lane) * 32, Y02[vt]); }
#pragma unroll
        for (int kt = 0; kt < 2; ++kt) { f32x16 R2 = MFMA32(pk8(W1[kt], 0), mb0, ZERO16); R2 = MFMA32(pk8(W1[kt], 1), mb1, R2);
#pragma unroll
            for (int sx = 0; sx < 2; ++sx) { const v4u rw = *(const v4u*)(rec + s3::R_R2 + ((2 * kt + sx) * 64 + lane) * 16);
                R2[8 * sx + 0] += bflo(rw.x); R2[8 * sx + 1] += bfhi(rw.x); R2[8 * sx + 2] += bflo(rw.y); R2[8 * sx + 3] += bfhi(rw.y); R2[8 * sx + 4] += bflo(rw.z); R2[8 * sx + 5] += bfhi(rw.z); R2[8 * sx + 6] += bflo(rw.w); R2[8 * sx + 7] += bfhi(rw.w); }
            *(bf16x8*)(rec + s3::R_R2 + ((2 * kt + 0) * 64 + lane) * 16) = pk8(R2, 0); *(bf16x8*)(rec + s3::R_R2 + ((2 * kt + 1) * 64 + lane) * 16) = pk8(R2, 1); }
    }
    asm volatile("s_waitcnt vmcnt(0)" ::: "memory");
    { bf16x8 Bhf[4];
#pragma unroll
      for (int s = 0; s < 4; ++s) Bhf[s] = *(const bf16x8*)(rec + s3::R_G + (s * 64 + lane) * 16);
      S1_IMG(s3::IMG2, Bhf); }
#pragma unroll
    for (int kt = 0; kt < 2; ++kt) { const bf16x8 b0 = frag_perm(scr + s3::IMG2, s3::P36, 32 * kt + t, 0, hh), b1 = frag_perm(scr + s3::IMG2, s3::P36, 32 * kt + t, 16, hh);
#pragma unroll
        for (int vt = 0; vt < 2; ++vt) { f32x16 Hh = load16bf(rec + s3::R_H + ((kt * 2 + vt) * 64 + lane) * 32); Hh = MFMA32(b0, pk8(W2[vt], 0), Hh); Hh = MFMA32(b1, pk8(W2[vt], 1), Hh);
            store16bf(rec + s3::R_H + ((kt * 2 + vt) * 64 + lane) * 32, Hh); }
#pragma unroll
        for (int kp = 0; kp < 2; ++kp) { f32x16 G = MFMA32(pk8(W1[kp], 0), b0, ZERO16); G = MFMA32(pk8(W1[kp], 1), b1, G);
            *(bf16x8*)(rec + s3::R_G + (((kt * 2 + kp) * 2 + 0) * 64 + lane) * 16) = pk8(G, 0); *(bf16x8*)(rec + s3::R_G + (((kt * 2 + kp) * 2 + 1) * 64 + lane) * 16) = pk8(G, 1); } }
#undef S1_IMG
#undef Lc
}

struct S2Pre { bf16x8 R2p[4]; v4u Y02a, Y02b; };
__device__ __forceinline__ void s2_prefetch(S2Pre& p, const unsigned char* rec, int vt, int lane) {
#pragma unroll
    for (int s = 0; s < 4; ++s) p.R2p[s] = *(const bf16x8*)(rec + s3::R_R2 + (s * 64 + lane) * 16);
    p.Y02a = *(const v4u*)(rec + s3::R_Y02 + (vt * 64 + lane) * 32); p.Y02b = *(const v4u*)(rec + s3::R_Y02 + (vt * 64 + lane) * 32 + 16);
}
__device__ __forceinline__ f32x16 unpack16(v4u a, v4u b) {
    return (f32x16){bflo(a.x), bfhi(a.x), bflo(a.y), bfhi(a.y), bflo(a.z), bfhi(a.z), bflo(a.w), bfhi(a.w), bflo(b.x), bfhi(b.x), bflo(b.y), bfhi(b.y), bflo(b.z), bfhi(b.z), bflo(b.w), bfhi(b.w)}; }
__device__ __forceinline__ void s2_chunk(LAS unsigned char* L, const unsigned char* rec, const S2Pre& p, LAS const float* gcrk, f32x16 (&ST)[2], const bf16* GB, bf16* OB, size_t row0, int h, int ntok, int vt, unsigned cnt, int lane_) {
    int lane = lane_; asm volatile("" : "+v"(lane));
    const int q = lane & 31, hi = lane >> 5;
    bf16x8 Gp[2][2][2];
#pragma unroll
    for (int mt = 0; mt < 2; ++mt)
#pragma unroll
        for (int kp = 0; kp < 2; ++kp) { Gp[mt][kp][0] = *(const bf16x8*)(rec + s3::R_G + (((mt * 2 + kp) * 2 + 0) * 64 + lane) * 16); Gp[mt][kp][1] = *(const bf16x8*)(rec + s3::R_G + (((mt * 2 + kp) * 2 + 1) * 64 + lane) * 16); }
    v4u Ha[2], Hb[2];
#pragma unroll
    for (int mt = 0; mt < 2; ++mt) { Ha[mt] = *(const v4u*)(rec + s3::R_H + ((mt * 2 + vt) * 64 + lane) * 32); Hb[mt] = *(const v4u*)(rec + s3::R_H + ((mt * 2 + vt) * 64 + lane) * 32 + 16); }
    const int tq = q < ntok ? q : 0;
    const bf16* gp = GB + (row0 + tq) * DM + h * HD + 32 * vt + 4 * hi; bf16* op = OB + (row0 + tq) * DM + h * HD + 32 * vt + 4 * hi;
    v4u Vp[2]; v2u gv[4];
#pragma unroll
    for (int e = 0; e < 2; ++e) Vp[e] = *(const v4u*)(rec + s3::R_V + ((2 * vt + e) * 64 + lane) * 16);
#pragma unroll
    for (int u = 0; u < 4; ++u) gv[u] = *(const v2u*)(gp + 8 * u);
    bf16x8 Sb[2][2];
#pragma unroll
    for (int kt = 0; kt < 2; ++kt) { Sb[kt][0] = pk8(ST[kt], 0); Sb[kt][1] = pk8(ST[kt], 1); }
    LAS float* YT = (LAS float*)(L + s3::YT + vt * 4608);
    {
        f32x16 Y = unpack16(p.Y02a, p.Y02b);
#pragma unroll
        for (int kt = 0; kt < 2; ++kt) { Y = MFMA32(p.R2p[2 * kt + 0], Sb[kt][0], Y); Y = MFMA32(p.R2p[2 * kt + 1], Sb[kt][1], Y); }
#pragma unroll
        for (int r = 0; r < 16; ++r) YT[crow(r, hi) * 36 + q] = Y[r];
    }
    {
        const int t = q, hh = hi;
        float y[16]; float s1 = 0.f, s2 = 0.f;
#pragma unroll
        for (int u = 0; u < 4; ++u) { const f32x4 v = *(LAS const f32x4*)(YT + t * 36 + 8 * u + 4 * hh); y[4 * u] = v.x; y[4 * u + 1] = v.y; y[4 * u + 2] = v.z; y[4 * u + 3] = v.w;
            s1 += (v.x + v.y) + (v.z + v.w); s2 += (v.x * v.x + v.y * v.y) + (v.z * v.z + v.w * v.w); }
        s1 = xhalf_sum(s1); s2 = xhalf_sum(s2);
        volatile LAS float* XCH = (volatile LAS float*)(L + s3::XCH);
        volatile LAS unsigned* FLG = (volatile LAS unsigned*)(L + s3::XCH + 1024);
        const int par = cnt & 1;
        if (hh == 0) { XCH[((par * 2 + vt) * 32 + t) * 2] = s1; XCH[((par * 2 + vt) * 32 + t) * 2 + 1] = s2; }
        asm volatile("s_waitcnt lgkmcnt(0)" ::: "memory");
        if (lane == 0) FLG[vt] = cnt + 1u;
        { unsigned spin = 0; while (FLG[vt ^ 1] < cnt + 1u) { __builtin_amdgcn_s_sleep(1); if (++spin > (1u << 22)) break; } }
        asm volatile("" ::: "memory");
        const float o1 = XCH[((par * 2 + (vt ^ 1)) * 32 + t) * 2], o2 = XCH[((par * 2 + (vt ^ 1)) * 32 + t) * 2 + 1];
        const float mean = (s1 + o1) * (1.0f / 64.0f), var = fmaxf((s2 + o2) * (1.0f / 64.0f) - mean * mean, 0.f);
        const float rstd = 1.0f / sqrtf(var + GN_EPS);
        const float rk = gcrk[64 + t];
        if (q < ntok) {
#pragma unroll
            for (int e = 0; e < 2; ++e) { const v4u vv = Vp[e];
                const float vf[8] = {bflo(vv.x), bfhi(vv.x), bflo(vv.y), bfhi(vv.y), bflo(vv.z), bfhi(vv.z), bflo(vv.w), bfhi(vv.w)};
#pragma unroll
                for (int e2 = 0; e2 < 2; ++e2) { const int u = 2 * e + e2, chb = 32 * vt + 8 * u + 4 * hh;
                    const f32x4 lg = *(LAS const f32x4*)(L + s3::PAR + 5 * 256 + chb * 4), lb = *(LAS const f32x4*)(L + s3::PAR + 6 * 256 + chb * 4);
                    const float gt[4] = {bflo(gv[u].x), bfhi(gv[u].x), bflo(gv[u].y), bfhi(gv[u].y)};
                    float o[4];
#pragma unroll
                    for (int j = 0; j < 4; ++j) o[j] = ((y[4 * u + j] - mean) * rstd * lg[j] + lb[j] + rk * vf[4 * e2 + j]) * gt[j];
                    v2u w; w.x = cvtpk(o[0], o[1]); w.y = cvtpk(o[2], o[3]); *(v2u*)(op + 8 * u) = w; } }
        }
    }
#pragma unroll
    for (int mt = 0; mt < 2; ++mt) { f32x16 acc = unpack16(Ha[mt], Hb[mt]);
#pragma unroll
        for (int g = 0; g < 4; ++g) { const f32x4 gc = *(LAS const f32x4*)(gcrk + 32 * mt + 8 * g + 4 * hi);
            acc[4 * g + 0] += gc.x * ST[mt][4 * g + 0]; acc[4 * g + 1] += gc.y * ST[mt][4 * g + 1]; acc[4 * g + 2] += gc.z * ST[mt][4 * g + 2]; acc[4 * g + 3] += gc.w * ST[mt][4 * g + 3]; }
#pragma unroll
        for (int kp = 0; kp < 2; ++kp) { acc = MFMA32(Gp[mt][kp][0], Sb[kp][0], acc); acc = MFMA32(Gp[mt][kp][1], Sb[kp][1], acc); }
        ST[mt] = acc; }
}

__device__ __forceinline__ void scan_wg(const Frame& F, const Args& AR, int w, bf16* OB_, unsigned& s2cnt) {
    LAS unsigned char* L = F.lds;
    int lane = lane_id(); asm volatile("" : "+v"(lane));
    const int wave = F.wave, tid = wave * 64 + lane;
    const bool sample = w >= 128;
    const int h = sample ? ((w - 128) * 32) >> 7 : (w & 15);
    const int nch = sample ? 1 : SEQ / 32, nitems = sample ? 32 : nch, ntok = sample ? DECS : 32;
    const bf16* PS = (const bf16*)(F.ws + WS_PS); const bf16* GB = (const bf16*)(F.ws + WS_GA);
    unsigned char* ring = F.ws + (sample ? WS_K + (size_t)(w - 128) * s3::RING_BYTES_WG : WS_RING + (size_t)w * s3::RING_BYTES_WG);
    __syncthreads();
    if (tid < 2) ((LAS unsigned*)(L + s3::XCH + 1024))[tid] = 0u;
    {
        const int j = tid >> 3, cb = (tid & 7) * 8;
        const float* p = AR.in[I_W2] + (size_t)j * DM + h * HD + cb; const f32x4 a0 = *(const f32x4*)p, a1 = *(const f32x4*)(p + 4);
        const float* p2 = AR.in[I_A2] + (size_t)j * DM + h * HD + cb; const f32x4 b0 = *(const f32x4*)p2, b1 = *(const f32x4*)(p2 + 4);
        const float wv[8] = {a0.x, a0.y, a0.z, a0.w, a1.x, a1.y, a1.z, a1.w}, av[8] = {b0.x, b0.y, b0.z, b0.w, b1.x, b1.y, b1.z, b1.w};
#pragma unroll
        for (int i = 0; i < 8; ++i) { *(LAS bf16*)(L + s3::W2T + (cb + i) * s3::P68 + 2 * j) = (bf16)cvtpk(wv[i], 0.f); *(LAS bf16*)(L + s3::A2T + (cb + i) * s3::P68 + 2 * j) = (bf16)cvtpk(av[i], 0.f); }
        for (int idx = tid; idx < 12 * 64; idx += NTHR) { const int arr = idx >> 6, c = idx & 63; const float* src;
            switch (arr) { case 0: src = AR.in[I_W0] + h * HD; break; case 1: src = AR.in[I_A0] + h * HD; break; case 2: src = AR.in[I_KK] + h * HD; break; case 3: src = AR.in[I_KA] + h * HD; break;
                case 4: src = AR.in[I_RK] + h * HD; break; case 5: src = AR.in[I_LNG] + h * HD; break; case 6: src = AR.in[I_LNB] + h * HD; break;
                case 7: src = AR.in[I_MU] + h * HD; break; case 8: src = AR.in[I_MU] + 1024 + h * HD; break; case 9: src = AR.in[I_MU] + 2048 + h * HD; break; case 10: src = AR.in[I_MU] + 3072; break; default: src = AR.in[I_MU] + 3136; break; }
            ((LAS float*)(L + s3::PAR))[idx] = src[c]; }
    }
    __syncthreads();
    const int nb = (nitems + 5) / 6;
    for (int j = 0; j <= nb; ++j) {
        int ln = lane; asm volatile("" : "+v"(ln));
        if (wave < 6) {
            const int item = 6 * j + wave;
            if (item < nitems) {
                int b, c; if (sample) { b = ((w - 128) * 32 + item) & 127; c = 0; } else { b = w >> 4; c = item; }
                const size_t row0 = sample ? (size_t)MP + (size_t)b * DECS : (size_t)b * SEQ + (size_t)c * 32;
                s1_chunk(AR, L, L + s3::SCR + wave * s3::SCRW, ring + (size_t)(item % s3::RING) * s3::R_SIZE, (LAS float*)(L + s3::GCRK) + (item % s3::RING) * 96, PS, row0, c == 0 ? (sample ? (const bf16*)(F.ws + WS_SROW) + (size_t)b * SHW : (const bf16*)(F.ws + WS_ZROW)) : nullptr, h, ntok, ln);
            }
        } else if (j >= 1) {
            const int vt = wave - 6;
            LAS f32x4* STS = (LAS f32x4*)(L + SMALL_OFF) + vt * 512 + ln;
            f32x16 ST[2];
#pragma unroll
            for (int a = 0; a < 2; ++a)
#pragma unroll
                for (int g = 0; g < 4; ++g) { const f32x4 x = STS[(a * 4 + g) * 64]; ST[a][4 * g + 0] = x.x; ST[a][4 * g + 1] = x.y; ST[a][4 * g + 2] = x.z; ST[a][4 * g + 3] = x.w; }
            const int i0 = 6 * (j - 1);
            for (int i = 0; i < 6; ++i) { const int item = i0 + i; if (item >= nitems) break;
                int b, c; if (sample) { b = ((w - 128) * 32 + item) & 127; c = 0; } else { b = w >> 4; c = item; }
                const size_t row0 = sample ? (size_t)MP + (size_t)b * DECS : (size_t)b * SEQ + (size_t)c * 32;
                const int q = ln & 31, hi = ln >> 5;
                if (c == 0) {
#pragma unroll
                    for (int kt = 0; kt < 2; ++kt) { ST[kt] = ZERO16;
                        if (sample) { const float* sp = AR.in[I_SWKV] + ((size_t)(b * NH + h) * HD + 32 * vt + q) * HD + 32 * kt + 4 * hi;
#pragma unroll
                            for (int g = 0; g < 4; ++g) { const f32x4 x = *(const f32x4*)(sp + 8 * g); ST[kt][4 * g + 0] = x.x; ST[kt][4 * g + 1] = x.y; ST[kt][4 * g + 2] = x.z; ST[kt][4 * g + 3] = x.w; } } }
                }
                S2Pre cur; s2_prefetch(cur, ring + (size_t)(item % s3::RING) * s3::R_SIZE, vt, ln);
                s2_chunk(L, ring + (size_t)(item % s3::RING) * s3::R_SIZE, cur, (LAS const float*)(L + s3::GCRK) + (item % s3::RING) * 96, ST, GB, OB_, row0, h, ntok, vt, (unsigned)item, ln);
                if (c == nch - 1) {
                    float* dp = F.out + (sample ? O_SWKV : O_PWKV) + (size_t)(b * NH + h) * HD * HD;
#pragma unroll
                    for (int kt = 0; kt < 2; ++kt)
#pragma unroll
                        for (int g = 0; g < 4; ++g) *(f32x4*)(dp + (size_t)(32 * vt + q) * HD + 32 * kt + 8 * g + 4 * hi) = (f32x4){ST[kt][4 * g + 0], ST[kt][4 * g + 1], ST[kt][4 * g + 2], ST[kt][4 * g + 3]};
                }
            }
#pragma unroll
            for (int a = 0; a < 2; ++a)
#pragma unroll
                for (int g = 0; g < 4; ++g) STS[(a * 4 + g) * 64] = (f32x4){ST[a][4 * g + 0], ST[a][4 * g + 1], ST[a][4 * g + 2], ST[a][4 * g + 3]};
        }
        asm volatile("s_waitcnt vmcnt(0)" ::: "memory");
        __syncthreads();
    }
}
__device__ __forceinline__ void final_norm(const Frame& F, const Args& AR, float* dst) {
    const int gw = F.vcu * NWAVES + F.wave, NGW = F.G * NWAVES;
    const float* ss = (const float*)(F.ws + WS_SS); const int lane = lane_id(); const GAS f32x4* gr = (const GAS f32x4*)AR.in[I_FING] + lane;
    for (int m = gw; m < MT; m += NGW) {
        const float sc = 1.0f / sqrtf(ss[m] * (1.f / DM) + NORM_EPS);
        GAS f32x4* xr = (GAS f32x4*)(F.out + (size_t)m * DM) + lane;
        GAS f32x4* yr = (GAS f32x4*)(dst + (size_t)m * DM) + lane;
#pragma unroll
        for (int j = 0; j < 4; ++j) { const f32x4 v = xr[64 * j], g = gr[64 * j]; yr[64 * j] = v * sc * g; }
    }
}

#ifndef MK_PER_PHASE
#define MK_PER_PHASE 0
#endif
constexpr int N_PHASES = 9;
__global__ void __launch_bounds__(NTHR, 2) hybrid_fwd(Args args) {
    extern __shared__ __attribute__((aligned(16))) unsigned char lds[];
    Frame F;
    F.lds = (LAS unsigned char*)lds;
    F.wave = __builtin_amdgcn_readfirstlane(threadIdx.x >> 6);
    F.G = gridDim.x; { const int bx = blockIdx.x; F.vcu = (F.G % 8 == 0) ? (bx % 8) * (F.G / 8) + bx / 8 : bx; }
    F.out = args.out; F.ws = args.ws;
    volatile LAS unsigned* MISC = (volatile LAS unsigned*)(F.lds + MISC_OFF);
    for (int u = threadIdx.x; u < (LDS_BYTES - LDSCTL_OFF) / 4; u += NTHR) ((LAS unsigned*)(F.lds + LDSCTL_OFF))[u] = 0u;
    __syncthreads();
    XcdBarrier bar; bar.bar = (unsigned*)(F.ws + WS_CTL) + CW_BAR; bar.x = 0; bar.st = nullptr;
    if (!MK_PER_PHASE) bar = xcd_barrier_post((unsigned*)(F.ws + WS_CTL) + CW_BAR, MISC + 8);
    const int lo = args.ph_lo, hi = args.ph_hi;
#ifndef DUP
#define DUP 0
#endif
#define REP(k) for (int rep_ = ((DUP >> (k)) & 1) ? 0 : 1; rep_ < 2; ++rep_)
#ifndef PHMASK
#define PHMASK 0x1ff
#endif
#define IN(k) ((((PHMASK) >> (k)) & 1) && lo <= (k) && (k) < hi)
#define SEAM(k) do { if (IN(k) && IN((k) + 1)) xcd_barrier(bar); } while (0)

    if (IN(0)) { REP(0) p0_prologue(F, args); }
    SEAM(0);
    if (IN(1)) {
        pg8::Gemm g{(const bf16*)(F.ws + WS_XN), (const bf16*)(F.ws + WS_W1T), MT, N1A, DM}; pg8::StaticOrder S; S.init(MT, N1A, F.G, (int)blockIdx.x);
        EpiG1 E{0, F.ws, F.out, 0};
        REP(1) pg8::gemm_phase<EpiG1, pg8::StaticOrder, true, true>(F.lds, g, S, E);
    }
    SEAM(1);
    if (IN(2)) { REP(2) { bf16* ob = (bf16*)(F.ws + (rep_ ? WS_Q : WS_PS)); for (int u = F.vcu; u < 1024 + 512; u += F.G) attn_unit(F, args, u, ob); } }
    SEAM(2);
    if (IN(3)) {
        pg8::Gemm g{(const bf16*)(F.ws + WS_XN), (const bf16*)(F.ws + WS_W1T) + (size_t)N1A * DM, MT, 17 * 256, DM}; pg8::StaticOrder S; S.init(MT, 17 * 256, F.G, (int)blockIdx.x);
        EpiG1 E{1, F.ws, F.out, 0};
        REP(3) pg8::gemm_phase<EpiG1, pg8::StaticOrder, true, true>(F.lds, g, S, E);
    }
    SEAM(3);
    if (IN(4)) { unsigned s2cnt = 0; const int bx = (int)blockIdx.x;
        REP(4) { bf16* ob = (bf16*)(F.ws + (rep_ ? WS_GA : WS_PS + (size_t)MT * SHW * 2 - (size_t)MT * DM * 2)); for (int w = bx; w < 192; w += F.G) scan_wg(F, args, w, ob, s2cnt); }
        if (F.G >= 256 ? bx >= 128 : true) {
            const int gg = F.G >= 256 ? F.G - 128 : F.G, cc = F.G >= 256 ? bx - 128 : bx;
            pg8::StaticOrder S; S.init(MT, DM, gg, cc);
            { pg8::Gemm g{(const bf16*)(F.ws + WS_XN), (const bf16*)(F.ws + WS_W1T) + (size_t)6912 * DM, MT, DM, DM}; EpiG1 E{1, F.ws, F.out, 17};
              pg8::gemm_phase<EpiG1, pg8::StaticOrder, true, true>(F.lds, g, S, E); }
            { pg8::Gemm g{(const bf16*)(F.ws + WS_Q), (const bf16*)(F.ws + WS_WAT), MT, DM, DM}; EpiGate E{0, (const bf16*)F.out, nullptr, (bf16*)F.out};
              REP(5) pg8::gemm_phase<EpiGate, pg8::StaticOrder, true, true>(F.lds, g, S, E); }
            { pg8::Gemm g{(const bf16*)(F.ws + WS_XN), (const bf16*)(F.ws + WS_W1T) + (size_t)7936 * DM, MT, DM, DM}; EpiG1 E{1, F.ws, F.out, 21};
              pg8::gemm_phase<EpiG1, pg8::StaticOrder, true, true>(F.lds, g, S, E); }
        } }
    SEAM(4);
    if (IN(6)) {
        pg8::Gemm g{(const bf16*)(F.ws + WS_GA), (const bf16*)(F.ws + WS_WBT), MT, DM, DM}; pg8::StaticOrder S; S.init(MT, DM, F.G, (int)blockIdx.x);
        EpiGate E{1, (const bf16*)F.out + (size_t)MT * DM, (const bf16*)F.out, (bf16*)(F.ws + WS_XN)};
        REP(6) pg8::gemm_phase<EpiGate, pg8::StaticOrder, true, true>(F.lds, g, S, E);
    }
    SEAM(6);
    if (IN(7)) {
        pg8::Gemm g{(const bf16*)(F.ws + WS_XN), (const bf16*)(F.ws + WS_WOT), MT, DM, DM}; pg8::StaticOrder S; S.init(MT, DM, F.G, (int)blockIdx.x);
        REP(7) { EpiOut E{args.in[I_XP], args.in[I_XS], F.out, (float*)(F.ws + WS_SS + (rep_ ? 0 : 192 * 1024))};
        pg8::gemm_phase<EpiOut, pg8::StaticOrder, true, true>(F.lds, g, S, E); }
    }
    SEAM(7);
    if (IN(8)) { REP(8) final_norm(F, args, rep_ ? F.out : (float*)(F.ws + WS_PS)); }
#undef IN
#undef SEAM
}

extern "C" void kernel_launch(void* const* d_in, const int* in_sizes, int n_in, void* d_out, int out_size, void* d_ws, size_t ws_size, hipStream_t stream) {
    static int grid = 0;
    if (grid == 0) {
        if (n_in != 24 || (size_t)out_size != O_END || ws_size < WS_END) { fprintf(stderr, "kernel_launch: unexpected sizes: n_in %d out %d ws %zu (need %zu)\n", n_in, out_size, ws_size, (size_t)WS_END); grid = -1; return; }
        int dev = 0, cus = 0;
        if (hipGetDevice(&dev) != hipSuccess || hipDeviceGetAttribute(&cus, hipDeviceAttributeMultiprocessorCount, dev) != hipSuccess) { grid = -1; return; }
        if (hipFuncSetAttribute((const void*)hybrid_fwd, hipFuncAttributeMaxDynamicSharedMemorySize, LDS_BYTES) != hipSuccess) { fprintf(stderr, "kernel_launch: hipFuncSetAttribute failed\n"); grid = -1; return; }
        int per_cu = 0;
        if (hipOccupancyMaxActiveBlocksPerMultiprocessor(&per_cu, (const void*)hybrid_fwd, NTHR, LDS_BYTES) != hipSuccess || per_cu < 1) fprintf(stderr, "kernel_launch: occupancy query says %d\n", per_cu);
        (void)hipGetLastError();
        grid = cus;
    }
    if (grid < 0) return;
    (void)hipMemsetAsync((char*)d_ws + WS_CTL, 0, CTL_ZERO_BYTES, stream);
    Args a{};
    for (int i = 0; i < 24; ++i) a.in[i] = (const float*)d_in[i];
    a.out = (float*)d_out; a.ws = (unsigned char*)d_ws;
#if MK_PER_PHASE
    for (int p = 0; p < N_PHASES; ++p) { a.ph_lo = p; a.ph_hi = p + 1; hipLaunchKernelGGL(hybrid_fwd, dim3(grid), dim3(NTHR), LDS_BYTES, stream, a); }
#else
    a.ph_lo = 0; a.ph_hi = N_PHASES; hipLaunchKernelGGL(hybrid_fwd, dim3(grid), dim3(NTHR), LDS_BYTES, stream, a);
#endif
}
```

Before: 1.656 ms.

## Prefetch attention and scan tiles into registers, rebalance phase-4 GEMM work sharing

The attention phase now loads the next unit's K/V window into registers while the current unit computes. The rel-bias table is built once for all 16 heads instead of per unit. The RWKV scan stages its shift-row loads ahead of use and gets a FULL specialisation for prompt chunks. Phase-4 GEMMs use a new ShareOrder schedule so blocks not running the scan take uneven tile shares, and gemm_phase receives the wave id explicitly. The cost is more register pressure from the prefetch buffers, which could lower occupancy or cause spills.

```diff
diff --git a/kernel.hip b/kernel.hip
--- a/kernel.hip
+++ b/kernel.hip
@@ -33,8 +33,8 @@
 __device__ __forceinline__ unsigned cvt_pk_bf16(float lo, float hi) { unsigned r; asm volatile("v_cvt_pk_bf16_f32 %0, %1, %2" : "=v"(r) : "v"(lo), "v"(hi)); return r; }
 typedef float f32x2 __attribute__((ext_vector_type(2)));
 template <class Epi, class Sched, bool ALIGN_EPI = false, bool SP2 = false>
-__device__ __forceinline__ void gemm_phase(PG8_LAS unsigned char* lds, const Gemm g, const Sched& S, const Epi& E) {
-    const int tid = threadIdx.x, wid = __builtin_amdgcn_readfirstlane(tid >> 6), lane = tid & 63, wr = wid >> 2, wc = wid & 3, fr = lane & 15, fq = lane >> 4;
+__device__ __forceinline__ void gemm_phase(PG8_LAS unsigned char* lds, const Gemm g, const Sched& S, const Epi& E, int wave_) {
+    const int wid = wave_, lane = (int)__builtin_amdgcn_mbcnt_hi(~0u, __builtin_amdgcn_mbcnt_lo(~0u, 0u)), tid = wid * 64 + lane,     wr = wid >> 2, wc = wid & 3, fr = lane & 15, fq = lane >> 4;
     const int K = g.K, nt = K / BK;
     unsigned voffA[2], voffB[2];
 #pragma unroll
@@ -245,10 +245,10 @@
     }
     nloc = mine > 0u ? mine : 1u; nx = cnt > 0u ? cnt : 1u;
 }
-__device__ __forceinline__ void xcd_barrier(const XcdBarrier& b) {
+__device__ __forceinline__ void xcd_barrier(const XcdBarrier& b, bool leader) {
     asm volatile("s_waitcnt vmcnt(0)" ::: "memory");
     __syncthreads();
-    if (threadIdx.x == 0) {
+    if (leader) {
         unsigned* bar = b.bar;
         __builtin_amdgcn_s_waitcnt(0);
         unsigned nloc = b.st[0], nx = b.st[1];
@@ -453,6 +453,19 @@
     }
 };
 
+struct ShareOrder {
+    int nM, nN, nwg, G, c0, ns;
+    __device__ void init(int M, int N, int G_, int c0_, int ns_) { nM = M / pg8::BM; nN = N / pg8::BM; nwg = nM * nN; G = G_; c0 = c0_; ns = ns_; }
+    __device__ bool next(int i, pg8::Unit& u) const {
+        const long L = (long)(i / ns) * G + c0 + (i % ns); if (L >= nwg) return false;
+        int wgid = (int)L; { const int q = nwg / pg8::NXCD, r = nwg % pg8::NXCD, xcd = wgid % pg8::NXCD, off = wgid / pg8::NXCD; wgid = (xcd < r ? xcd * (q + 1) : r * (q + 1) + (xcd - r) * q) + off; }
+        const int nig = pg8::WGM * nN, gid = wgid / nig, fm = gid * pg8::WGM, gsz = (nM - fm) < pg8::WGM ? (nM - fm) : pg8::WGM;
+        u.pm = fm + ((wgid % nig) % gsz); u.pn = (wgid % nig) / gsz; return true;
+    }
+    __device__ __forceinline__ void a_ready(const pg8::Unit&) const {}
+    __device__ __forceinline__ void done(const pg8::Unit&) const {}
+};
+
 __device__ const unsigned char T5B[132] = {0, 1, 2, 3, 4, 5, 6, 7, 8, 9, 10, 11, 12, 13, 14, 15, 16, 16, 16, 17, 17, 18, 18, 18, 19, 19, 19, 20, 20, 20, 20, 21, 21, 21, 21, 22, 22, 22, 22, 22, 23, 23, 23, 23, 23, 23, 24, 24, 24, 24, 24, 24, 25, 25, 25, 25, 25, 25, 25, 26, 26, 26, 26, 26, 26, 26, 26, 27, 27, 27, 27, 27, 27, 27, 27, 27, 27, 28, 28, 28, 28, 28, 28, 28, 28, 28, 28, 29, 29, 29, 29, 29, 29, 29, 29, 29, 29, 29, 29, 30, 30, 30, 30, 30, 30, 30, 30, 30, 30, 30, 30, 30, 30, 31, 31, 31, 31, 31, 31, 31, 31, 31, 31, 31, 31, 31, 31, 31, 31, 31, 31, 31};
 constexpr int AT_KP = 144, AT_VP = 520, AT_VT_OFF = 256 * AT_KP, AT_BT_OFF = AT_VT_OFF + 64 * AT_VP;
 __device__ __forceinline__ int crow(int r, int hi) { return (r & 3) + 8 * (r >> 2) + 4 * hi; }
@@ -473,7 +486,7 @@
     const int kt0 = MODE == 0 ? i : 0;
     f32x16 sc[5];
     const float sink = AR.in[I_SINK][h];
-    const LAS float* bt = BT + g * 192 + 32 + dq - 4 * hi;
+    const LAS float* bt = BT + h * 192 + 32 + dq - 4 * hi;
     float mx = sink;
 #pragma unroll
     for (int t = 0; t < 5; ++t) { const LAS unsigned char* kp = KL + (32 * (kt0 + t) + q) * AT_KP + 16 * hi; f32x16 a = {0.f, 0.f, 0.f, 0.f, 0.f, 0.f, 0.f, 0.f, 0.f, 0.f, 0.f, 0.f, 0.f, 0.f, 0.f, 0.f};
@@ -517,49 +530,67 @@
             *(v2u*)(op + dv0) = w; }
 }
 
-__device__ __forceinline__ void attn_unit(const Frame& F, const Args& AR, int unit, bf16* OB_) {
-    LAS unsigned char* KL = F.lds; LAS unsigned char* VT = F.lds + AT_VT_OFF; LAS float* BT = (LAS float*)(F.lds + AT_BT_OFF);
+struct AttnStage { v4u kx[4], vx[4]; };
+__device__ __forceinline__ void attn_stage_load(AttnStage& st, const Frame& F, int unit, int tid) {
     const bf16* Kb = (const bf16*)(F.ws + WS_K); const bf16* Vb = (const bf16*)(F.ws + WS_V);
-    const int tid = F.wave * 64 + lane_id();
+    const int kvh = unit & 3, n = (unit >> 2) & 31, b = unit >> 7, t0 = (n - 1) * 128;
+#pragma unroll
+    for (int it = 0; it < 4; ++it) { const int c = it * NTHR + tid, key = c >> 3, part = c & 7, tok = t0 + key; st.kx[it] = (v4u){0u, 0u, 0u, 0u};
+        if (tok >= 0) st.kx[it] = *(const v4u*)(Kb + (size_t)(b * SEQ + tok) * KVW + kvh * HD + part * 8); }
+#pragma unroll
+    for (int it = 0; it < 4; ++it) { const int c = it * NTHR + tid, key = c & 255, part = c >> 8, tok = t0 + key; st.vx[it] = (v4u){0u, 0u, 0u, 0u};
+        if (tok >= 0) st.vx[it] = *(const v4u*)(Vb + (size_t)(b * SEQ + tok) * KVW + kvh * HD + part * 8); }
+}
+__device__ __forceinline__ void attn_stage_write(const AttnStage& st, const Frame& F, int tid) {
+    LAS unsigned char* KL = F.lds; LAS unsigned char* VT = F.lds + AT_VT_OFF;
+#pragma unroll
+    for (int it = 0; it < 4; ++it) { const int c = it * NTHR + tid, key = c >> 3, part = c & 7; *(LAS v4u*)(KL + key * AT_KP + part * 16) = st.kx[it]; }
+#pragma unroll
+    for (int it = 0; it < 4; ++it) { const int c = it * NTHR + tid, key = c & 255, part = c >> 8; const v4u val = st.vx[it];
+        LAS bf16* vt = (LAS bf16*)(VT + (part * 8) * AT_VP + key * 2);
+        vt[0 * (AT_VP / 2)] = (bf16)val.x; vt[1 * (AT_VP / 2)] = (bf16)(val.x >> 16); vt[2 * (AT_VP / 2)] = (bf16)val.y; vt[3 * (AT_VP / 2)] = (bf16)(val.y >> 16);
+        vt[4 * (AT_VP / 2)] = (bf16)val.z; vt[5 * (AT_VP / 2)] = (bf16)(val.z >> 16); vt[6 * (AT_VP / 2)] = (bf16)val.w; vt[7 * (AT_VP / 2)] = (bf16)(val.w >> 16); }
+}
+__device__ __forceinline__ void attn_stage_sample(const Frame& F, const Args& AR, int su, int tid) {
+    LAS unsigned char* KL = F.lds; LAS unsigned char* VT = F.lds + AT_VT_OFF;
+    const bf16* Kb = (const bf16*)(F.ws + WS_K); const bf16* Vb = (const bf16*)(F.ws + WS_V);
+    const int kvh = su & 3, b = su >> 2;
+    for (int c = tid; c < 160 * 8; c += NTHR) {
+        { const int key = c >> 3, part = c & 7; v4u val = (v4u){0u, 0u, 0u, 0u};
+          if (key < 128) { const float* src = AR.in[I_CK] + ((size_t)(b * WIN + key) * NKV + kvh) * HD + part * 8; const f32x4 a = *(const f32x4*)src, bb = *(const f32x4*)(src + 4);
+              val.x = pk2(a.x, a.y); val.y = pk2(a.z, a.w); val.z = pk2(bb.x, bb.y); val.w = pk2(bb.z, bb.w);
+              if (key >= 8) { float* d = F.out + O_SKW + ((size_t)(b * WIN + key - 8) * NKV + kvh) * HD + part * 8; *(f32x4*)d = a; *(f32x4*)(d + 4) = bb; } }
+          else if (key < 136) val = *(const v4u*)(Kb + (size_t)(MP + b * DECS + key - 128) * KVW + kvh * HD + part * 8);
+          *(LAS v4u*)(KL + key * AT_KP + part * 16) = val; }
+        { const int key = c % 160, part = c / 160; v4u val = (v4u){0u, 0u, 0u, 0u};
+          if (key < 128) { const float* src = AR.in[I_CV] + ((size_t)(b * WIN + key) * NKV + kvh) * HD + part * 8; const f32x4 a = *(const f32x4*)src, bb = *(const f32x4*)(src + 4);
+              val.x = pk2(a.x, a.y); val.y = pk2(a.z, a.w); val.z = pk2(bb.x, bb.y); val.w = pk2(bb.z, bb.w);
+              if (key >= 8) { float* d = F.out + O_SVW + ((size_t)(b * WIN + key - 8) * NKV + kvh) * HD + part * 8; *(f32x4*)d = a; *(f32x4*)(d + 4) = bb; } }
+          else if (key < 136) val = *(const v4u*)(Vb + (size_t)(MP + b * DECS + key - 128) * KVW + kvh * HD + part * 8);
+          LAS bf16* vt = (LAS bf16*)(VT + (part * 8) * AT_VP + key * 2);
+          vt[0 * (AT_VP / 2)] = (bf16)val.x; vt[1 * (AT_VP / 2)] = (bf16)(val.x >> 16); vt[2 * (AT_VP / 2)] = (bf16)val.y; vt[3 * (AT_VP / 2)] = (bf16)(val.y >> 16);
+          vt[4 * (AT_VP / 2)] = (bf16)val.z; vt[5 * (AT_VP / 2)] = (bf16)(val.z >> 16); vt[6 * (AT_VP / 2)] = (bf16)val.w; vt[7 * (AT_VP / 2)] = (bf16)(val.w >> 16); }
+    }
+}
+__device__ __forceinline__ void attn_phase(const Frame& F, const Args& AR, bf16* OB_) {
+    LAS float* BT = (LAS float*)(F.lds + AT_BT_OFF);
+    int lane = lane_id(); asm volatile("" : "+v"(lane));
+    const int tid = F.wave * 64 + lane;
     __syncthreads();
-    int b, kvh, n = 0;
-    const bool sample = unit >= 1024;
-    if (!sample) {
-        kvh = unit & 3; n = (unit >> 2) & 31; b = unit >> 7;
-        const int t0 = (n - 1) * 128;
-#pragma unroll
-        for (int it = 0; it < 4; ++it) { const int c = it * NTHR + tid, key = c >> 3, part = c & 7, tok = t0 + key; v4u val = (v4u){0u, 0u, 0u, 0u};
-            if (tok >= 0) val = *(const v4u*)(Kb + (size_t)(b * SEQ + tok) * KVW + kvh * HD + part * 8);
-            *(LAS v4u*)(KL + key * AT_KP + part * 16) = val; }
-#pragma unroll
-        for (int it = 0; it < 4; ++it) { const int c = it * NTHR + tid, key = c & 255, part = c >> 8, tok = t0 + key; v4u val = (v4u){0u, 0u, 0u, 0u};
-            if (tok >= 0) val = *(const v4u*)(Vb + (size_t)(b * SEQ + tok) * KVW + kvh * HD + part * 8);
-            LAS bf16* vt = (LAS bf16*)(VT + (part * 8) * AT_VP + key * 2);
-            vt[0 * (AT_VP / 2)] = (bf16)val.x; vt[1 * (AT_VP / 2)] = (bf16)(val.x >> 16); vt[2 * (AT_VP / 2)] = (bf16)val.y; vt[3 * (AT_VP / 2)] = (bf16)(val.y >> 16);
-            vt[4 * (AT_VP / 2)] = (bf16)val.z; vt[5 * (AT_VP / 2)] = (bf16)(val.z >> 16); vt[6 * (AT_VP / 2)] = (bf16)val.w; vt[7 * (AT_VP / 2)] = (bf16)(val.w >> 16); }
-    } else {
-        const int su = unit - 1024; kvh = su & 3; b = su >> 2;
-        for (int c = tid; c < 160 * 8; c += NTHR) {
-            { const int key = c >> 3, part = c & 7; v4u val = (v4u){0u, 0u, 0u, 0u};
-              if (key < 128) { const float* src = AR.in[I_CK] + ((size_t)(b * WIN + key) * NKV + kvh) * HD + part * 8; const f32x4 a = *(const f32x4*)src, bb = *(const f32x4*)(src + 4);
-                  val.x = pk2(a.x, a.y); val.y = pk2(a.z, a.w); val.z = pk2(bb.x, bb.y); val.w = pk2(bb.z, bb.w);
-                  if (key >= 8) { float* d = F.out + O_SKW + ((size_t)(b * WIN + key - 8) * NKV + kvh) * HD + part * 8; *(f32x4*)d = a; *(f32x4*)(d + 4) = bb; } }
-              else if (key < 136) val = *(const v4u*)(Kb + (size_t)(MP + b * DECS + key - 128) * KVW + kvh * HD + part * 8);
-              *(LAS v4u*)(KL + key * AT_KP + part * 16) = val; }
-            { const int key = c % 160, part = c / 160; v4u val = (v4u){0u, 0u, 0u, 0u};
-              if (key < 128) { const float* src = AR.in[I_CV] + ((size_t)(b * WIN + key) * NKV + kvh) * HD + part * 8; const f32x4 a = *(const f32x4*)src, bb = *(const f32x4*)(src + 4);
-                  val.x = pk2(a.x, a.y); val.y = pk2(a.z, a.w); val.z = pk2(bb.x, bb.y); val.w = pk2(bb.z, bb.w);
-                  if (key >= 8) { float* d = F.out + O_SVW + ((size_t)(b * WIN + key - 8) * NKV + kvh) * HD + part * 8; *(f32x4*)d = a; *(f32x4*)(d + 4) = bb; } }
-              else if (key < 136) val = *(const v4u*)(Vb + (size_t)(MP + b * DECS + key - 128) * KVW + kvh * HD + part * 8);
-              LAS bf16* vt = (LAS bf16*)(VT + (part * 8) * AT_VP + key * 2);
-              vt[0 * (AT_VP / 2)] = (bf16)val.x; vt[1 * (AT_VP / 2)] = (bf16)(val.x >> 16); vt[2 * (AT_VP / 2)] = (bf16)val.y; vt[3 * (AT_VP / 2)] = (bf16)(val.y >> 16);
-              vt[4 * (AT_VP / 2)] = (bf16)val.z; vt[5 * (AT_VP / 2)] = (bf16)(val.z >> 16); vt[6 * (AT_VP / 2)] = (bf16)val.w; vt[7 * (AT_VP / 2)] = (bf16)(val.w >> 16); }
-        }
-    }
-    for (int idx = tid; idx < 4 * 192; idx += NTHR) { const int g = idx / 192, d = idx - g * 192 - 32; BT[idx] = (d >= 0 && d <= 128) ? AR.in[I_RELB][(int)T5B[d] * NH + kvh * 4 + g] : -INFINITY; }
-    __syncthreads();
-    if (!sample) { for (int task = F.wave; task < 16; task += NWAVES) attn_task<0>(F, AR, OB_, b, kvh, n, task >> 2, task & 3); }
-    else if (F.wave == 0) attn_task<1>(F, AR, OB_, b, kvh, 0, 0, 0);
+    for (int idx = tid; idx < 16 * 192; idx += NTHR) { const int hh_ = idx / 192, d = idx - hh_ * 192 - 32; BT[idx] = (d >= 0 && d <= 128) ? AR.in[I_RELB][(int)T5B[d] * NH + hh_] : -INFINITY; }
+    AttnStage st;
+    int u = F.vcu;
+    if (u < 1024) attn_stage_load(st, F, u, tid);
+    for (; u < 1024 + 512; u += F.G) {
+        __syncthreads();
+        const bool sample = u >= 1024;
+        if (!sample) attn_stage_write(st, F, tid); else attn_stage_sample(F, AR, u - 1024, tid);
+        __syncthreads();
+        const int un = u + F.G;
+        if (un < 1024) attn_stage_load(st, F, un, tid);
+        if (!sample) { const int kvh = u & 3, n = (u >> 2) & 31, b = u >> 7; for (int task = F.wave; task < 16; task += NWAVES) attn_task<0>(F, AR, OB_, b, kvh, n, task >> 2, task & 3); }
+        else if (F.wave == 0) { const int su = u - 1024; attn_task<1>(F, AR, OB_, su >> 2, su & 3, 0, 0, 0); }
+    }
 }
 
 namespace s3 {
@@ -600,15 +631,22 @@
 __device__ __forceinline__ float tanh_fast(float x) { return 1.0f - 2.0f * __builtin_amdgcn_rcpf(__expf(2.0f * x) + 1.0f); }
 __device__ __forceinline__ float xhalf_sum(float x) { return x + __shfl_xor(x, 32); }
 
-__device__ __forceinline__ void s1_stage(LAS unsigned char* stg, const bf16* PS, size_t row0, const bf16* vrow, int col0, int nrows, int lane) {
-    v4u x[5];
+__device__ __forceinline__ f32x16 unpack16(v4u a, v4u b) {
+    return (f32x16){bflo(a.x), bfhi(a.x), bflo(a.y), bfhi(a.y), bflo(a.z), bfhi(a.z), bflo(a.w), bfhi(a.w), bflo(b.x), bfhi(b.x), bflo(b.y), bfhi(b.y), bflo(b.z), bfhi(b.z), bflo(b.w), bfhi(b.w)}; }
+struct S1Rows { v4u x[5]; };
+__device__ __forceinline__ void s1_stage_load(S1Rows& r, const bf16* PS, size_t row0, const bf16* vrow, int col0, int nrows, int lane) {
+    const unsigned char* base = (const unsigned char*)(PS + row0 * SHW + col0);
+    const unsigned char* vb = (const unsigned char*)(vrow ? vrow + col0 : PS + row0 * SHW + col0);
 #pragma unroll
     for (int i = 0; i < 5; ++i) { const int p = lane + 64 * i; int row = p >> 3; const int piece = p & 7; if (row > nrows) row = nrows;
-        const bf16* rp = (row == 0 && vrow) ? vrow : PS + (row0 + row - 1) * SHW;
-        if (i < 4 || lane < 8) x[i] = *(const v4u*)(rp + col0 + piece * 8); }
+        const int off = (row - 1) * (SHW * 2) + piece * 16;
+        const unsigned char* src = (row == 0 && vrow) ? vb + piece * 16 : base + off;
+        if (i < 4 || lane < 8) r.x[i] = *(const v4u*)src; }
+}
+__device__ __forceinline__ void s1_stage_write(LAS unsigned char* stg, const S1Rows& r, int lane) {
 #pragma unroll
     for (int i = 0; i < 5; ++i) { const int p = lane + 64 * i; const int row = p >> 3, piece = p & 7;
-        if (i < 4 || lane < 8) { LAS unsigned char* d = stg + row * 136 + piece * 16; *(LAS v2u*)d = (v2u){x[i].x, x[i].y}; *(LAS v2u*)(d + 8) = (v2u){x[i].z, x[i].w}; } }
+        if (i < 4 || lane < 8) { LAS unsigned char* d = stg + row * 136 + piece * 16; *(LAS v2u*)d = (v2u){r.x[i].x, r.x[i].y}; *(LAS v2u*)(d + 8) = (v2u){r.x[i].z, r.x[i].w}; } }
 }
 __device__ __forceinline__ f32x4 s1_z4(LAS const unsigned char* stg, int t, int off, f32x4 mu, bool act) {
     const v2u cu = *(LAS const v2u*)(stg + (t + 1) * 136 + off), pu = *(LAS const v2u*)(stg + t * 136 + off);
@@ -618,22 +656,24 @@
     return z;
 }
 
+template <bool FULL  >
 __device__ __forceinline__ void s1_chunk(const Args& AR, LAS unsigned char* L, LAS unsigned char* scr, unsigned char* rec, LAS float* gcrk, const bf16* PS, size_t row0, const bf16* vrow  , int h, int ntok, int lane_) {
     int lane = lane_; asm volatile("" : "+v"(lane));
     const int t = lane & 31, hh = lane >> 5;
-    const bool act = t < ntok;
+    const bool act = FULL ? true : (t < ntok);
     LAS unsigned char* stg = scr + s3::RM0;
     float lw[32]; unsigned asgp[16];
     {
         bf16x8 TWf[4], ALf[4];
-        s1_stage(stg, PS, row0, vrow, 3072, ntok, lane);
+        S1Rows rw_, ra_; s1_stage_load(rw_, PS, row0, vrow, 3072, ntok, lane); s1_stage_load(ra_, PS, row0, vrow, 3136, ntok, lane);
+        s1_stage_write(stg, rw_, lane);
 #pragma unroll
         for (int s = 0; s < 4; ++s) { const int jb = 16 * s + 8 * hh;
             const f32x4 w0 = s1_z4(stg, t, jb * 2, *(LAS const f32x4*)(L + s3::PAR + 10 * 256 + jb * 4), act), w1 = s1_z4(stg, t, jb * 2 + 8, *(LAS const f32x4*)(L + s3::PAR + 10 * 256 + (jb + 4) * 4), act);
             const float tw[8] = {tanh_fast(w0[0]), tanh_fast(w0[1]), tanh_fast(w0[2]), tanh_fast(w0[3]), tanh_fast(w1[0]), tanh_fast(w1[1]), tanh_fast(w1[2]), tanh_fast(w1[3])};
             TWf[s] = pk8f(tw); }
         __builtin_amdgcn_sched_barrier(0);
-        s1_stage(stg, PS, row0, vrow, 3136, ntok, lane);
+        s1_stage_write(stg, ra_, lane);
 #pragma unroll
         for (int s = 0; s < 4; ++s) { const int jb = 16 * s + 8 * hh;
             const f32x4 a0 = s1_z4(stg, t, jb * 2, *(LAS const f32x4*)(L + s3::PAR + 11 * 256 + jb * 4), act), a1 = s1_z4(stg, t, jb * 2 + 8, *(LAS const f32x4*)(L + s3::PAR + 11 * 256 + (jb + 4) * 4), act);
@@ -664,9 +704,11 @@
         x += __builtin_bit_cast(float, __builtin_amdgcn_update_dpp(0, __builtin_bit_cast(int, x), 0x142, 0xA, 0xF, false));
         Lc[sl] = x; }
     __builtin_amdgcn_sched_barrier(0);
+    S1Rows rv_, rk_, rr_;
+    s1_stage_load(rv_, PS, row0, vrow, 2 * 1024 + h * HD, ntok, lane); s1_stage_load(rk_, PS, row0, vrow, 1 * 1024 + h * HD, ntok, lane); s1_stage_load(rr_, PS, row0, vrow, 0 * 1024 + h * HD, ntok, lane);
     {
         float zv[32]; bf16x8 Vf[4];
-        s1_stage(stg, PS, row0, vrow, 2 * 1024 + h * HD, ntok, lane);
+        s1_stage_write(stg, rv_, lane);
 #pragma unroll
         for (int u = 0; u < 8; ++u) { const int chb = 8 * u + 4 * hh;
             const f32x4 c = s1_z4(stg, t, chb * 2, *(LAS const f32x4*)(L + s3::PAR + 9 * 256 + chb * 4), act);
@@ -687,7 +729,7 @@
     f32x16 Mab = ZERO16, Mak = ZERO16, Mrk = ZERO16, Mrb = ZERO16;
     {
         unsigned zkp[16]; float ss = 0.f;
-        s1_stage(stg, PS, row0, vrow, 1 * 1024 + h * HD, ntok, lane);
+        s1_stage_write(stg, rk_, lane);
 #pragma unroll
         for (int u = 0; u < 8; ++u) { const int chb = 8 * u + 4 * hh;
             const f32x4 b = s1_z4(stg, t, chb * 2, *(LAS const f32x4*)(L + s3::PAR + 8 * 256 + chb * 4), act);
@@ -699,7 +741,7 @@
         const float invn = 1.0f / fmaxf(sqrtf(ss), 1e-12f);
         const int last = (lane & 32) | 31;
         __builtin_amdgcn_sched_barrier(0);
-        s1_stage(stg, PS, row0, vrow, 0 * 1024 + h * HD, ntok, lane);
+        s1_stage_write(stg, rr_, lane);
 #pragma unroll
         for (int s = 0; s < 4; ++s) {
             unsigned aw[4], rw[4], bw[4], kw[4], hw[4];
@@ -711,7 +753,7 @@
                 const float zk4[4] = {bflo(zkp[2 * u]), bfhi(zkp[2 * u]), bflo(zkp[2 * u + 1]), bfhi(zkp[2 * u + 1])}, as4[4] = {bflo(asgp[2 * u]), bfhi(asgp[2 * u]), bflo(asgp[2 * u + 1]), bfhi(asgp[2 * u + 1])};
 #pragma unroll
                 for (int j = 0; j < 4; ++j) { const int sl = 4 * u + j;
-                    const float lp = __shfl_up(Lc[sl], 1); const float e2 = __expf(Lc[sl]), e1 = __expf(t == 0 ? 0.f : lp), e3 = __builtin_amdgcn_rcpf(e2), gcv = __shfl(e2, last), e4 = gcv * e3;
+                    const float e2 = __expf(Lc[sl]); const float e2lo = __shfl_up(e2, 1); const float e1 = t == 0 ? 1.0f : e2lo  , e3 = __builtin_amdgcn_rcpf(e2), gcv = __shfl(e2, last), e4 = gcv * e3;
                     const float kn = zk4[j] * kkw[j] * invn, kp = zk4[j] * (1.0f + (as4[j] - 1.0f) * kaw[j]), bb = kn * as4[j];
                     at[j] = -kn * e1; rt[j] = zr[j] * e2; bt[j] = bb * e3; kt[j] = kp * e3; bh[j] = bb * e4; kh[j] = kp * e4; rk += zr[j] * kp * rkw[j]; }
 #pragma unroll
@@ -731,6 +773,7 @@
     }
 #pragma unroll
     for (int r = 0; r < 16; ++r) { const int rr = crow(r, hh); Mab[r] = (t < rr) ? Mab[r] : 0.f; Mak[r] = (t < rr) ? Mak[r] : 0.f; Mrk[r] = (t <= rr) ? Mrk[r] : 0.f; Mrb[r] = (t <= rr) ? Mrb[r] : 0.f; }
+    bf16x8 Atf[4];
 #pragma unroll
     for (int kt = 0; kt < 2; ++kt)
 #pragma unroll
@@ -755,19 +798,21 @@
             const bf16x8 n0 = pk8(Pn, 0), n1 = pk8(Pn, 1);
             Tm = MFMA32(frag_perm(scr + s3::RM1, s3::P36, t, 0, hh), n0, Tm); Tm = MFMA32(frag_perm(scr + s3::RM1, s3::P36, t, 16, hh), n1, Tm);
             Pm = Pn;
+            if (lv == 1) {
+#pragma unroll
+                for (int s = 0; s < 4; ++s) Atf[s] = *(const bf16x8*)(rec + s3::R_G + 4096 + (s * 64 + lane) * 16); }
         }
         store_rm(scr + s3::RM0, s3::P36, Tm, t, hh);
     }
     f32x16 W1[2];
-    asm volatile("s_waitcnt vmcnt(0)" ::: "memory");
-    { bf16x8 Atf[4];
-#pragma unroll
-      for (int s = 0; s < 4; ++s) Atf[s] = *(const bf16x8*)(rec + s3::R_G + 4096 + (s * 64 + lane) * 16);
-      S1_IMG(s3::IMG2, Atf); }
+    S1_IMG(s3::IMG2, Atf);
 #pragma unroll
     for (int nt = 0; nt < 2; ++nt) { W1[nt] = ZERO16;
 #pragma unroll
         for (int s = 0; s < 2; ++s) W1[nt] = MFMA32(frag_nat(scr + s3::RM0, s3::P36, t, 16 * s + 8 * hh), frag_nat(scr + s3::IMG2, s3::P36, 32 * nt + t, 16 * s + 8 * hh), W1[nt]); }
+    v4u Rtp[4], H0a[4], H0b[4]; bf16x8 Bhf[4];
+#pragma unroll
+    for (int s = 0; s < 4; ++s) Rtp[s] = *(const v4u*)(rec + s3::R_R2 + (s * 64 + lane) * 16);
     f32x16 W2[2];
     {
         store_rm(scr + s3::RM1, s3::P36, Mak, t, hh);
@@ -785,6 +830,8 @@
 #pragma unroll
             for (int s = 0; s < 2; ++s) Y02[vt] = MFMA32(frag_nat(scr + s3::RM1, s3::P36, t, 16 * s + 8 * hh), frag_nat(scr + s3::IMGV, s3::P36, 32 * vt + t, 16 * s + 8 * hh), Y02[vt]); }
     }
+#pragma unroll
+    for (int s = 0; s < 4; ++s) { if (s < 2) { H0a[s] = *(const v4u*)(rec + s3::R_H + (s * 64 + lane) * 32); H0b[s] = *(const v4u*)(rec + s3::R_H + (s * 64 + lane) * 32 + 16); } Bhf[s] = *(const bf16x8*)(rec + s3::R_G + (s * 64 + lane) * 16); }
     {
         store_rm(scr + s3::RM1, s3::P36, Mrb, t, hh);
         const bf16x8 mb0 = frag_perm(scr + s3::RM1, s3::P36, t, 0, hh), mb1 = frag_perm(scr + s3::RM1, s3::P36, t, 16, hh);
@@ -794,19 +841,17 @@
 #pragma unroll
         for (int kt = 0; kt < 2; ++kt) { f32x16 R2 = MFMA32(pk8(W1[kt], 0), mb0, ZERO16); R2 = MFMA32(pk8(W1[kt], 1), mb1, R2);
 #pragma unroll
-            for (int sx = 0; sx < 2; ++sx) { const v4u rw = *(const v4u*)(rec + s3::R_R2 + ((2 * kt + sx) * 64 + lane) * 16);
+            for (int sx = 0; sx < 2; ++sx) { const v4u rw = Rtp[2 * kt + sx];
                 R2[8 * sx + 0] += bflo(rw.x); R2[8 * sx + 1] += bfhi(rw.x); R2[8 * sx + 2] += bflo(rw.y); R2[8 * sx + 3] += bfhi(rw.y); R2[8 * sx + 4] += bflo(rw.z); R2[8 * sx + 5] += bfhi(rw.z); R2[8 * sx + 6] += bflo(rw.w); R2[8 * sx + 7] += bfhi(rw.w); }
             *(bf16x8*)(rec + s3::R_R2 + ((2 * kt + 0) * 64 + lane) * 16) = pk8(R2, 0); *(bf16x8*)(rec + s3::R_R2 + ((2 * kt + 1) * 64 + lane) * 16) = pk8(R2, 1); }
     }
-    asm volatile("s_waitcnt vmcnt(0)" ::: "memory");
-    { bf16x8 Bhf[4];
-#pragma unroll
-      for (int s = 0; s < 4; ++s) Bhf[s] = *(const bf16x8*)(rec + s3::R_G + (s * 64 + lane) * 16);
-      S1_IMG(s3::IMG2, Bhf); }
+    S1_IMG(s3::IMG2, Bhf);
+#pragma unroll
+    for (int s = 2; s < 4; ++s) { H0a[s] = *(const v4u*)(rec + s3::R_H + (s * 64 + lane) * 32); H0b[s] = *(const v4u*)(rec + s3::R_H + (s * 64 + lane) * 32 + 16); }
 #pragma unroll
     for (int kt = 0; kt < 2; ++kt) { const bf16x8 b0 = frag_perm(scr + s3::IMG2, s3::P36, 32 * kt + t, 0, hh), b1 = frag_perm(scr + s3::IMG2, s3::P36, 32 * kt + t, 16, hh);
 #pragma unroll
-        for (int vt = 0; vt < 2; ++vt) { f32x16 Hh = load16bf(rec + s3::R_H + ((kt * 2 + vt) * 64 + lane) * 32); Hh = MFMA32(b0, pk8(W2[vt], 0), Hh); Hh = MFMA32(b1, pk8(W2[vt], 1), Hh);
+        for (int vt = 0; vt < 2; ++vt) { f32x16 Hh = unpack16(H0a[kt * 2 + vt], H0b[kt * 2 + vt]); Hh = MFMA32(b0, pk8(W2[vt], 0), Hh); Hh = MFMA32(b1, pk8(W2[vt], 1), Hh);
             store16bf(rec + s3::R_H + ((kt * 2 + vt) * 64 + lane) * 32, Hh); }
 #pragma unroll
         for (int kp = 0; kp < 2; ++kp) { f32x16 G = MFMA32(pk8(W1[kp], 0), b0, ZERO16); G = MFMA32(pk8(W1[kp], 1), b1, G);
@@ -821,8 +866,6 @@
     for (int s = 0; s < 4; ++s) p.R2p[s] = *(const bf16x8*)(rec + s3::R_R2 + (s * 64 + lane) * 16);
     p.Y02a = *(const v4u*)(rec + s3::R_Y02 + (vt * 64 + lane) * 32); p.Y02b = *(const v4u*)(rec + s3::R_Y02 + (vt * 64 + lane) * 32 + 16);
 }
-__device__ __forceinline__ f32x16 unpack16(v4u a, v4u b) {
-    return (f32x16){bflo(a.x), bfhi(a.x), bflo(a.y), bfhi(a.y), bflo(a.z), bfhi(a.z), bflo(a.w), bfhi(a.w), bflo(b.x), bfhi(b.x), bflo(b.y), bfhi(b.y), bflo(b.z), bfhi(b.z), bflo(b.w), bfhi(b.w)}; }
 __device__ __forceinline__ void s2_chunk(LAS unsigned char* L, const unsigned char* rec, const S2Pre& p, LAS const float* gcrk, f32x16 (&ST)[2], const bf16* GB, bf16* OB, size_t row0, int h, int ntok, int vt, unsigned cnt, int lane_) {
     int lane = lane_; asm volatile("" : "+v"(lane));
     const int q = lane & 31, hi = lane >> 5;
@@ -928,7 +971,8 @@
             if (item < nitems) {
                 int b, c; if (sample) { b = ((w - 128) * 32 + item) & 127; c = 0; } else { b = w >> 4; c = item; }
                 const size_t row0 = sample ? (size_t)MP + (size_t)b * DECS : (size_t)b * SEQ + (size_t)c * 32;
-                s1_chunk(AR, L, L + s3::SCR + wave * s3::SCRW, ring + (size_t)(item % s3::RING) * s3::R_SIZE, (LAS float*)(L + s3::GCRK) + (item % s3::RING) * 96, PS, row0, c == 0 ? (sample ? (const bf16*)(F.ws + WS_SROW) + (size_t)b * SHW : (const bf16*)(F.ws + WS_ZROW)) : nullptr, h, ntok, ln);
+                if (sample) s1_chunk<false>(AR, L, L + s3::SCR + wave * s3::SCRW, ring + (size_t)(item % s3::RING) * s3::R_SIZE, (LAS float*)(L + s3::GCRK) + (item % s3::RING) * 96, PS, row0, c == 0 ? (sample ? (const bf16*)(F.ws + WS_SROW) + (size_t)b * SHW : (const bf16*)(F.ws + WS_ZROW)) : nullptr, h, ntok, ln);
+                else s1_chunk<true>(AR, L, L + s3::SCR + wave * s3::SCRW, ring + (size_t)(item % s3::RING) * s3::R_SIZE, (LAS float*)(L + s3::GCRK) + (item % s3::RING) * 96, PS, row0, c == 0 ? (sample ? (const bf16*)(F.ws + WS_SROW) + (size_t)b * SHW : (const bf16*)(F.ws + WS_ZROW)) : nullptr, h, ntok, ln);
             }
         } else if (j >= 1) {
             const int vt = wave - 6;
@@ -1006,47 +1050,48 @@
 #define PHMASK 0x1ff
 #endif
 #define IN(k) ((((PHMASK) >> (k)) & 1) && lo <= (k) && (k) < hi)
-#define SEAM(k) do { if (IN(k) && IN((k) + 1)) xcd_barrier(bar); } while (0)
+#define SEAM(k) do { if (IN(k) && IN((k) + 1)) xcd_barrier(bar, F.wave == 0 && lane_id() == 0); } while (0)
 
     if (IN(0)) { REP(0) p0_prologue(F, args); }
     SEAM(0);
     if (IN(1)) {
         pg8::Gemm g{(const bf16*)(F.ws + WS_XN), (const bf16*)(F.ws + WS_W1T), MT, N1A, DM}; pg8::StaticOrder S; S.init(MT, N1A, F.G, (int)blockIdx.x);
         EpiG1 E{0, F.ws, F.out, 0};
-        REP(1) pg8::gemm_phase<EpiG1, pg8::StaticOrder, true, true>(F.lds, g, S, E);
+        REP(1) pg8::gemm_phase<EpiG1, pg8::StaticOrder, true, true>(F.lds, g, S, E, F.wave);
     }
     SEAM(1);
-    if (IN(2)) { REP(2) { bf16* ob = (bf16*)(F.ws + (rep_ ? WS_Q : WS_PS)); for (int u = F.vcu; u < 1024 + 512; u += F.G) attn_unit(F, args, u, ob); } }
+    if (IN(2)) { REP(2) { bf16* ob = (bf16*)(F.ws + (rep_ ? WS_Q : WS_PS)); attn_phase(F, args, ob); } }
     SEAM(2);
     if (IN(3)) {
         pg8::Gemm g{(const bf16*)(F.ws + WS_XN), (const bf16*)(F.ws + WS_W1T) + (size_t)N1A * DM, MT, 17 * 256, DM}; pg8::StaticOrder S; S.init(MT, 17 * 256, F.G, (int)blockIdx.x);
         EpiG1 E{1, F.ws, F.out, 0};
-        REP(3) pg8::gemm_phase<EpiG1, pg8::StaticOrder, true, true>(F.lds, g, S, E);
+        REP(3) pg8::gemm_phase<EpiG1, pg8::StaticOrder, true, true>(F.lds, g, S, E, F.wave);
     }
     SEAM(3);
     if (IN(4)) { unsigned s2cnt = 0; const int bx = (int)blockIdx.x;
         REP(4) { bf16* ob = (bf16*)(F.ws + (rep_ ? WS_GA : WS_PS + (size_t)MT * SHW * 2 - (size_t)MT * DM * 2)); for (int w = bx; w < 192; w += F.G) scan_wg(F, args, w, ob, s2cnt); }
         if (F.G >= 256 ? bx >= 128 : true) {
-            const int gg = F.G >= 256 ? F.G - 128 : F.G, cc = F.G >= 256 ? bx - 128 : bx;
-            pg8::StaticOrder S; S.init(MT, DM, gg, cc);
+            ShareOrder S;
+            if (F.G >= 256) { if (bx < 192) S.init(MT, DM, 192, bx - 128, 1); else if (bx < 256) S.init(MT, DM, 192, 64 + 2 * (bx - 192), 2); else S.init(MT, DM, 192, 1 << 20, 1); }
+            else S.init(MT, DM, F.G, bx, 1);
             { pg8::Gemm g{(const bf16*)(F.ws + WS_XN), (const bf16*)(F.ws + WS_W1T) + (size_t)6912 * DM, MT, DM, DM}; EpiG1 E{1, F.ws, F.out, 17};
-              pg8::gemm_phase<EpiG1, pg8::StaticOrder, true, true>(F.lds, g, S, E); }
+              pg8::gemm_phase<EpiG1, ShareOrder, true, true>(F.lds, g, S, E, F.wave); }
             { pg8::Gemm g{(const bf16*)(F.ws + WS_Q), (const bf16*)(F.ws + WS_WAT), MT, DM, DM}; EpiGate E{0, (const bf16*)F.out, nullptr, (bf16*)F.out};
-              REP(5) pg8::gemm_phase<EpiGate, pg8::StaticOrder, true, true>(F.lds, g, S, E); }
+              REP(5) pg8::gemm_phase<EpiGate, ShareOrder, true, true>(F.lds, g, S, E, F.wave); }
             { pg8::Gemm g{(const bf16*)(F.ws + WS_XN), (const bf16*)(F.ws + WS_W1T) + (size_t)7936 * DM, MT, DM, DM}; EpiG1 E{1, F.ws, F.out, 21};
-              pg8::gemm_phase<EpiG1, pg8::StaticOrder, true, true>(F.lds, g, S, E); }
+              pg8::gemm_phase<EpiG1, ShareOrder, true, true>(F.lds, g, S, E, F.wave); }
         } }
     SEAM(4);
     if (IN(6)) {
         pg8::Gemm g{(const bf16*)(F.ws + WS_GA), (const bf16*)(F.ws + WS_WBT), MT, DM, DM}; pg8::StaticOrder S; S.init(MT, DM, F.G, (int)blockIdx.x);
         EpiGate E{1, (const bf16*)F.out + (size_t)MT * DM, (const bf16*)F.out, (bf16*)(F.ws + WS_XN)};
-        REP(6) pg8::gemm_phase<EpiGate, pg8::StaticOrder, true, true>(F.lds, g, S, E);
+        REP(6) pg8::gemm_phase<EpiGate, pg8::StaticOrder, true, true>(F.lds, g, S, E, F.wave);
     }
     SEAM(6);
     if (IN(7)) {
         pg8::Gemm g{(const bf16*)(F.ws + WS_XN), (const bf16*)(F.ws + WS_WOT), MT, DM, DM}; pg8::StaticOrder S; S.init(MT, DM, F.G, (int)blockIdx.x);
         REP(7) { EpiOut E{args.in[I_XP], args.in[I_XS], F.out, (float*)(F.ws + WS_SS + (rep_ ? 0 : 192 * 1024))};
-        pg8::gemm_phase<EpiOut, pg8::StaticOrder, true, true>(F.lds, g, S, E); }
+        pg8::gemm_phase<EpiOut, pg8::StaticOrder, true, true>(F.lds, g, S, E, F.wave); }
     }
     SEAM(7);
     if (IN(8)) { REP(8) final_norm(F, args, rep_ ? F.out : (float*)(F.ws + WS_PS)); }
```

New measurement: 1.570 ms. 5.2% less time.
